# Performance work log

Measured on AMD Instinct MI355X. Metric: run time of the kernel, lower is better.

## Reference

```python
"""Hybrid streaming encoder trunk: one inference step for two request groups sharing weights.

Per layer (pre-RMSNorm, adaLN shift/scale/gate from the per-sequence conditioning c):
  token-mixing sub-layer: one combined input projection of the modulated input feeds two
  parallel branches -- stick-breaking attention (8 heads x 64, no positional encoding,
  strictly causal) and an mLSTM matrix memory (4 heads x 128, causal width-4 depthwise conv
  + SiLU on the q/k path, exponential input gate, sigmoid forget gate, running-max
  stabiliser, chunkwise-parallel form with CHUNK=64) -- each branch is projected to D_MODEL,
  merged by per-channel sigmoid gates computed from the input, then one output projection
  and an adaLN-gated residual add;
  channel-mixing sub-layer: SwiGLU FFN with an adaLN-gated residual add.
One final RMSNorm.

Inputs
  x_prompt (BATCH, SEQ, D_MODEL), x_sample (DEC_BATCH, DEC_SEQ, D_MODEL)
  c_prompt (BATCH, D_MODEL), c_sample (DEC_BATCH, D_MODEL)
  cache_sb_k, cache_sb_v (DEPTH, DEC_BATCH, PAST_LEN, SB_HEADS, SB_HEAD_DIM)
  state_mlstm_C (DEPTH, DEC_BATCH, ML_HEADS, ML_HEAD_DIM, ML_HEAD_DIM)   [value dim, key dim]
  state_mlstm_n (DEPTH, DEC_BATCH, ML_HEADS, ML_HEAD_DIM)
  state_mlstm_m (DEPTH, DEC_BATCH, ML_HEADS)          (stabilised: true C = C * exp(m))
  state_conv    (DEPTH, DEC_BATCH, CONV_W - 1, 2 * ML_WIDTH)  last pre-conv q/k rows
  weights (leading DEPTH axis, except final_g)
Output tuple
  (y_prompt (BATCH, SEQ, D_MODEL), y_sample (DEC_BATCH, DEC_SEQ, D_MODEL),
   k_prompt, v_prompt (DEPTH, BATCH, SEQ, SB_HEADS, SB_HEAD_DIM),
   C_prompt (DEPTH, BATCH, ML_HEADS, ML_HEAD_DIM, ML_HEAD_DIM), n_prompt (DEPTH, BATCH, ML_HEADS, ML_HEAD_DIM),
   m_prompt (DEPTH, BATCH, ML_HEADS), conv_prompt (DEPTH, BATCH, CONV_W - 1, 2 * ML_WIDTH),
   k_sample, v_sample (DEPTH, DEC_BATCH, DEC_SEQ, SB_HEADS, SB_HEAD_DIM),
   C_sample, n_sample, m_sample, conv_sample (DEPTH, DEC_BATCH, ...))
"""
import math
import jax, jax.numpy as jnp
from jax import lax
import numpy as np

D_MODEL = 1024
BATCH = 8
SEQ = 2048
DEPTH = 1
DEC_BATCH = 16
DEC_SEQ = 64
PAST_LEN = 1024

CHUNK = 64
Q_BLOCK = 128
SB_HEADS = 8
SB_HEAD_DIM = 64
SB_WIDTH = SB_HEADS * SB_HEAD_DIM
ML_HEADS = 4
ML_HEAD_DIM = 128
ML_WIDTH = ML_HEADS * ML_HEAD_DIM
CONV_W = 4
D_FF = -(-8 * D_MODEL // (3 * 256)) * 256
EPS = 1e-6
IN_SPLITS = (SB_WIDTH, SB_WIDTH, SB_WIDTH,
             2 * ML_WIDTH,
             ML_WIDTH, ML_WIDTH,
             ML_HEADS, ML_HEADS,
             D_MODEL, D_MODEL)
IN_WIDTH = 3 * SB_WIDTH + 4 * ML_WIDTH + 2 * ML_HEADS + 2 * D_MODEL


def _rmsnorm(x, g):
    xf = x.astype(jnp.float32)
    y = xf * lax.rsqrt(jnp.mean(xf * xf, axis=-1, keepdims=True) + EPS) * g.astype(jnp.float32)
    return y.astype(x.dtype)


def _stick_breaking(q, k, v, q_start):
    B, L, H, dh = q.shape
    T = k.shape[1]
    blk = min(Q_BLOCK, L)
    nb = L // blk
    qb = jnp.moveaxis(q.reshape(B, nb, blk, H, dh), 1, 0)
    pos = (q_start + jnp.arange(L)).reshape(nb, blk)
    k_pos = jnp.arange(T)
    scale = 1.0 / math.sqrt(dh)

    def one_block(args):
        qi, pi = args
        z = jnp.einsum('bqhd,bkhd->bhqk', qi, k).astype(jnp.float32) * scale
        mask = k_pos[None, :] < pi[:, None]
        log_1mb = jnp.where(mask, jax.nn.log_sigmoid(-z), 0.0)
        tail = lax.cumsum(log_1mb, axis=3, reverse=True) - log_1mb
        a = jnp.where(mask, jnp.exp(jax.nn.log_sigmoid(z) + tail), 0.0)
        return jnp.einsum('bhqk,bkhd->bqhd', a.astype(v.dtype), v)

    out = lax.map(one_block, (qb, pos))
    return jnp.moveaxis(out, 0, 1).reshape(B, L, H * dh)


def _mlstm_chunk(carry, inp):
    C, n, m = carry
    q, k, v, log_i, log_f = inp
    L = q.shape[2]
    b = jnp.cumsum(log_f, axis=-1)
    tril = jnp.tril(jnp.ones((L, L), bool))
    d_log = b[..., :, None] - b[..., None, :] + log_i[..., None, :]
    d_log = jnp.where(tril, d_log, -jnp.inf)
    inter = b + m[..., None]
    m_t = jnp.maximum(inter, jnp.max(d_log, axis=-1))
    w_intra = jnp.exp(d_log - m_t[..., None])
    w_inter = jnp.exp(inter - m_t)
    s = jnp.einsum('bhtd,bhsd->bhts', q, k) * w_intra
    num = jnp.einsum('bhts,bhsd->bhtd', s, v) + w_inter[..., None] * jnp.einsum('bhvk,bhtk->bhtv', C, q)
    den = jnp.sum(s, axis=-1) + w_inter * jnp.einsum('bhk,bhtk->bht', n, q)
    h = num / jnp.maximum(jnp.abs(den), jnp.exp(-m_t))[..., None]
    b_last = b[..., -1]
    g = b_last[..., None] - b + log_i
    m_new = jnp.maximum(b_last + m, jnp.max(g, axis=-1))
    wg = jnp.exp(g - m_new[..., None])
    decay = jnp.exp(b_last + m - m_new)
    C_new = decay[..., None, None] * C + jnp.einsum('bhs,bhsv,bhsk->bhvk', wg, v, k)
    n_new = decay[..., None] * n + jnp.einsum('bhs,bhsk->bhk', wg, k)
    return (C_new, n_new, m_new), h


def _to_chunks(a, n_chunks, csz):
    B, H = a.shape[:2]
    a = a.reshape((B, H, n_chunks, csz) + a.shape[3:])
    return jnp.moveaxis(a, 2, 0)


def _mlstm(q, k, v, log_i, log_f, C0, n0, m0):
    B, L, H, d = q.shape
    f32 = jnp.float32
    qh, kh, vh = (jnp.swapaxes(a.astype(f32), 1, 2) for a in (q, k, v))
    li, lf = (jnp.swapaxes(a.astype(f32), 1, 2) for a in (log_i, log_f))
    csz = min(CHUNK, L)
    nc = L // csz
    xs = tuple(_to_chunks(a, nc, csz) for a in (qh, kh, vh, li, lf))
    carry0 = (C0.astype(f32), n0.astype(f32), m0.astype(f32))
    (C1, n1, m1), hs = lax.scan(_mlstm_chunk, carry0, xs)
    h = jnp.moveaxis(hs, 0, 2).reshape(B, H, L, d)
    return jnp.swapaxes(h, 1, 2), C1, n1, m1


def _layer(x, c, sb_k_past, sb_v_past, C0, n0, m0, conv0,
           norm1_g, norm2_g, w_ada, b_ada, w_in, b_if, w_conv, b_conv, ml_norm_g,
           w_a, w_b, w_out, w_ff_gate, w_ff_up, w_ff_down):
    B, L, _ = x.shape
    q_start = sb_k_past.shape[1]
    mod = jax.nn.silu(c) @ w_ada + b_ada
    sh1, sc1, g1, sh2, sc2, g2 = jnp.split(mod[:, None, :], 6, axis=-1)

    u = _rmsnorm(x, norm1_g) * (1 + sc1) + sh1
    proj = u @ w_in
    idx = np.cumsum(IN_SPLITS)[:-1]
    sq, sk, sv, mqk_pre, mv, mo, mi, mf, ga, gb = jnp.split(proj, idx, axis=-1)

    k_new = sk.reshape(B, L, SB_HEADS, SB_HEAD_DIM)
    v_new = sv.reshape(B, L, SB_HEADS, SB_HEAD_DIM)
    k_all = jnp.concatenate([sb_k_past.astype(k_new.dtype), k_new], axis=1)
    v_all = jnp.concatenate([sb_v_past.astype(v_new.dtype), v_new], axis=1)
    y_a = _stick_breaking(sq.reshape(B, L, SB_HEADS, SB_HEAD_DIM), k_all, v_all, q_start)

    xpad = jnp.concatenate([conv0.astype(mqk_pre.dtype), mqk_pre], axis=1)
    conv = b_conv + sum(xpad[:, j:j + L, :] * w_conv[j] for j in range(CONV_W))
    conv = jax.nn.silu(conv)
    conv_new = xpad[:, L:, :]
    mq, mk = jnp.split(conv, 2, axis=-1)
    mq = mq.reshape(B, L, ML_HEADS, ML_HEAD_DIM)
    mk = mk.reshape(B, L, ML_HEADS, ML_HEAD_DIM) * (1.0 / math.sqrt(ML_HEAD_DIM))
    mvh = mv.reshape(B, L, ML_HEADS, ML_HEAD_DIM)
    log_i = (mi + b_if[:ML_HEADS]).astype(jnp.float32)
    log_f = jax.nn.log_sigmoid((mf + b_if[ML_HEADS:]).astype(jnp.float32))
    h, C1, n1, m1 = _mlstm(mq, mk, mvh, log_i, log_f, C0, n0, m0)
    h = h * lax.rsqrt(jnp.mean(h * h, axis=-1, keepdims=True) + EPS)
    h = (h.reshape(B, L, ML_WIDTH) * ml_norm_g.astype(jnp.float32)).astype(x.dtype)
    y_b = jax.nn.sigmoid(mo) * h

    merged = jax.nn.sigmoid(ga) * (y_a @ w_a) + jax.nn.sigmoid(gb) * (y_b @ w_b)
    x = x + g1 * (merged @ w_out)

    u2 = _rmsnorm(x, norm2_g) * (1 + sc2) + sh2
    x = x + g2 * ((jax.nn.silu(u2 @ w_ff_gate) * (u2 @ w_ff_up)) @ w_ff_down)
    return x, (k_new, v_new, C1, n1, m1, conv_new)


def setup_inputs(seed: int = 0) -> dict:
    key = jax.random.key(seed)
    ks = iter(jax.random.split(key, 40))
    f32 = jnp.float32

    def nrm(shape, scale):
        return jax.random.normal(next(ks), shape, f32) * scale

    def gain(shape):
        return 1.0 + nrm(shape, 0.02)

    b_if = jnp.concatenate([nrm((DEPTH, ML_HEADS), 0.1),
                            jnp.linspace(3.0, 6.0, ML_HEADS, dtype=f32)[None, :] + nrm((DEPTH, ML_HEADS), 0.1)], axis=-1)
    return {
        'x_prompt': nrm((BATCH, SEQ, D_MODEL), 1.0),
        'x_sample': nrm((DEC_BATCH, DEC_SEQ, D_MODEL), 1.0),
        'c_prompt': nrm((BATCH, D_MODEL), 1.0),
        'c_sample': nrm((DEC_BATCH, D_MODEL), 1.0),
        'cache_sb_k': nrm((DEPTH, DEC_BATCH, PAST_LEN, SB_HEADS, SB_HEAD_DIM), 1.0),
        'cache_sb_v': nrm((DEPTH, DEC_BATCH, PAST_LEN, SB_HEADS, SB_HEAD_DIM), 1.0),
        'state_mlstm_C': nrm((DEPTH, DEC_BATCH, ML_HEADS, ML_HEAD_DIM, ML_HEAD_DIM), 0.3),
        'state_mlstm_n': nrm((DEPTH, DEC_BATCH, ML_HEADS, ML_HEAD_DIM), 0.3),
        'state_mlstm_m': nrm((DEPTH, DEC_BATCH, ML_HEADS), 1.0),
        'state_conv': nrm((DEPTH, DEC_BATCH, CONV_W - 1, 2 * ML_WIDTH), 1.0),
        'norm1_g': gain((DEPTH, D_MODEL)),
        'norm2_g': gain((DEPTH, D_MODEL)),
        'w_ada': nrm((DEPTH, D_MODEL, 6 * D_MODEL), 0.5 * D_MODEL ** -0.5),
        'b_ada': nrm((DEPTH, 6 * D_MODEL), 0.02),
        'w_in': nrm((DEPTH, D_MODEL, IN_WIDTH), D_MODEL ** -0.5),
        'b_if': b_if,
        'w_conv': nrm((DEPTH, CONV_W, 2 * ML_WIDTH), CONV_W ** -0.5),
        'b_conv': nrm((DEPTH, 2 * ML_WIDTH), 0.02),
        'ml_norm_g': gain((DEPTH, ML_WIDTH)),
        'w_a': nrm((DEPTH, SB_WIDTH, D_MODEL), SB_WIDTH ** -0.5),
        'w_b': nrm((DEPTH, ML_WIDTH, D_MODEL), ML_WIDTH ** -0.5),
        'w_out': nrm((DEPTH, D_MODEL, D_MODEL), D_MODEL ** -0.5),
        'w_ff_gate': nrm((DEPTH, D_MODEL, D_FF), D_MODEL ** -0.5),
        'w_ff_up': nrm((DEPTH, D_MODEL, D_FF), D_MODEL ** -0.5),
        'w_ff_down': nrm((DEPTH, D_FF, D_MODEL), D_FF ** -0.5),
        'final_g': gain((D_MODEL,)),
    }


def reference(x_prompt, x_sample, c_prompt, c_sample, cache_sb_k, cache_sb_v,
              state_mlstm_C, state_mlstm_n, state_mlstm_m, state_conv,
              norm1_g, norm2_g, w_ada, b_ada, w_in, b_if, w_conv, b_conv, ml_norm_g,
              w_a, w_b, w_out, w_ff_gate, w_ff_up, w_ff_down, final_g):
    f32 = jnp.float32
    bp = x_prompt.shape[0]
    hp, hs = x_prompt, x_sample
    p_states, s_states = [], []
    for l in range(DEPTH):
        params = (norm1_g[l], norm2_g[l], w_ada[l], b_ada[l], w_in[l], b_if[l], w_conv[l], b_conv[l],
                  ml_norm_g[l], w_a[l], w_b[l], w_out[l], w_ff_gate[l], w_ff_up[l], w_ff_down[l])
        empty_kv = jnp.zeros((bp, 0, SB_HEADS, SB_HEAD_DIM), x_prompt.dtype)
        hp, sp = _layer(hp, c_prompt, empty_kv, empty_kv,
                        jnp.zeros((bp, ML_HEADS, ML_HEAD_DIM, ML_HEAD_DIM), f32),
                        jnp.zeros((bp, ML_HEADS, ML_HEAD_DIM), f32),
                        jnp.zeros((bp, ML_HEADS), f32),
                        jnp.zeros((bp, CONV_W - 1, 2 * ML_WIDTH), x_prompt.dtype),
                        *params)
        hs, ss = _layer(hs, c_sample, cache_sb_k[l], cache_sb_v[l], state_mlstm_C[l],
                        state_mlstm_n[l], state_mlstm_m[l], state_conv[l], *params)
        p_states.append(sp)
        s_states.append(ss)
    y_prompt = _rmsnorm(hp, final_g)
    y_sample = _rmsnorm(hs, final_g)
    pk, pv, pC, pn, pm, pconv = (jnp.stack([st[i] for st in p_states]) for i in range(6))
    sk, sv, sC, sn, sm, sconv = (jnp.stack([st[i] for st in s_states]) for i in range(6))
    return (y_prompt, y_sample, pk, pv, pC, pn, pm, pconv, sk, sv, sC, sn, sm, sconv)
```

## Files before the change

### kernel.hip

```cpp
#include <hip/hip_runtime.h>
#include <hip/hip_cooperative_groups.h>
#include <stdint.h>
#include <stdio.h>
namespace cg = cooperative_groups;

#ifndef ONE_LAUNCH
#define ONE_LAUNCH 1
#endif

typedef unsigned short bf16_t;
using bf16x8 = __attribute__((ext_vector_type(8))) short;
using f32x4 = __attribute__((ext_vector_type(4))) float;

#define NTHREADS 512
#define LDS_BYTES 131072
constexpr int kNP = 16384;
constexpr int kT = 17408;
constexpr int kINW = 5640;

struct Params {
  const float *x_prompt, *x_sample, *c_prompt, *c_sample, *cache_k, *cache_v, *st_C, *st_n, *st_m, *st_conv;
  const float *norm1_g, *norm2_g, *w_ada, *b_ada, *w_in, *b_if, *w_conv, *b_conv, *ml_norm_g, *w_a, *w_b, *w_out,
      *w_gate, *w_up, *w_down, *final_g;
  float* out;
  bf16_t *Wt_in, *Wt_a, *Wt_b, *Wt_out, *Wt_gu, *Wt_down;
  float *wg, *modp, *modf;
  bf16_t *U, *Qb, *Kp, *Ks, *VTp, *VTs, *MQK, *MVTp, *MVTs, *SO, *GA, *GB;
  float *GI, *LF, *GV, *DENc;
  bf16_t *Qc, *KTc, *SWc;
  bf16_t *YA, *YB, *MER;
  float* X1;
  bf16_t* HFF;
  unsigned* counter;
};

constexpr size_t O_YP = 0;
constexpr size_t O_YS = O_YP + 16777216;
constexpr size_t O_KP = O_YS + 1048576;
constexpr size_t O_VP = O_KP + 8388608;
constexpr size_t O_CP = O_VP + 8388608;
constexpr size_t O_NP = O_CP + 524288;
constexpr size_t O_MP = O_NP + 4096;
constexpr size_t O_CVP = O_MP + 32;
constexpr size_t O_KS = O_CVP + 24576;
constexpr size_t O_VS = O_KS + 524288;
constexpr size_t O_CS = O_VS + 524288;
constexpr size_t O_NS = O_CS + 1048576;
constexpr size_t O_MS = O_NS + 8192;
constexpr size_t O_CVS = O_MS + 64;

typedef __bf16 hwbf16x2_t __attribute__((ext_vector_type(2)));
typedef float hwf32x2_t __attribute__((ext_vector_type(2)));
__device__ __forceinline__ bf16_t f2bf(float f) {
  __bf16 r = (__bf16)f;
  return __builtin_bit_cast(unsigned short, r);
}
__device__ __forceinline__ float bf2f(bf16_t h) { return __uint_as_float(((unsigned)h) << 16); }
__device__ __forceinline__ unsigned pack2(float a, float b) {
  hwf32x2_t v = {a, b};
  hwbf16x2_t r = __builtin_convertvector(v, hwbf16x2_t);
  return __builtin_bit_cast(unsigned, r);
}
__device__ __forceinline__ float sigm(float x) { return __builtin_amdgcn_rcpf(1.0f + __expf(-x)); }
__device__ __forceinline__ float silu(float x) { return x * __builtin_amdgcn_rcpf(1.0f + __expf(-x)); }
__device__ __forceinline__ float logsig(float x) { return fminf(x, 0.f) - __logf(1.0f + __expf(-fabsf(x))); }
__device__ __forceinline__ float wave_sum(float v) {
#pragma unroll
  for (int o = 32; o > 0; o >>= 1) v += __shfl_xor(v, o);
  return v;
}
__device__ __forceinline__ float wave_max(float v) {
#pragma unroll
  for (int o = 32; o > 0; o >>= 1) v = fmaxf(v, __shfl_xor(v, o));
  return v;
}
__device__ __forceinline__ int seq_of(int row) { return row < kNP ? (row >> 11) : 8 + ((row - kNP) >> 6); }
__device__ __forceinline__ const float* xrow(const Params& p, int row) {
  return row < kNP ? p.x_prompt + (size_t)row * 1024 : p.x_sample + (size_t)(row - kNP) * 1024;
}
__device__ __forceinline__ int launder_tid() {
  int t = threadIdx.x;
  asm volatile("" : "+v"(t));
  return t;
}
__device__ __forceinline__ bf16x8 lds8(const void* p) { return *(const bf16x8*)p; }
#define MFMA(a, b, c) __builtin_amdgcn_mfma_f32_16x16x32_bf16(a, b, c, 0, 0, 0)

__device__ __forceinline__ void glds16(const void* g, void* l) {
  __builtin_amdgcn_global_load_lds((const unsigned*)g, (unsigned*)l, 16, 0, 0);
}
__device__ __forceinline__ void gemm_stage(const bf16_t* __restrict__ A, int lda, const bf16_t* __restrict__ B, int ldb,
                                           int k0, char* st) {
  const int tid = launder_tid();
#pragma unroll
  for (int i = 0; i < 4; i++) {
    int b = tid + i * 512;
    int row = b >> 3;
    int ch = (b & 7) ^ (row & 7);
    glds16(A + (size_t)row * lda + k0 + ch * 8, st + b * 16);
  }
#pragma unroll
  for (int i = 0; i < 2; i++) {
    int b = tid + i * 512;
    int row = b >> 3;
    int ch = (b & 7) ^ (row & 7);
    glds16(B + (size_t)row * ldb + k0 + ch * 8, st + 32768 + b * 16);
  }
}
__device__ __forceinline__ void gemm_mainloop(const bf16_t* __restrict__ A, int lda, const bf16_t* __restrict__ B,
                                              int ldb, int K, char* smem, f32x4 (&acc)[4][4]) {
  const int tid = launder_tid(), lane = tid & 63, w = tid >> 6, wr = w >> 1, wc = w & 1;
  const int fr = lane & 15, fq = lane >> 4;
  const int nt = K >> 6;
  __syncthreads();
  gemm_stage(A, lda, B, ldb, 0, smem);
  for (int t = 0; t < nt; t++) {
    asm volatile("s_waitcnt vmcnt(0)" ::: "memory");
    __syncthreads();
    if (t + 1 < nt) gemm_stage(A, lda, B, ldb, (t + 1) << 6, smem + ((t + 1) & 1) * 49152);
    const char* sa = smem + (t & 1) * 49152;
    const char* sb = sa + 32768;
#pragma unroll
    for (int ks = 0; ks < 2; ks++) {
      bf16x8 af[4], bfr[4];
      const int ch = ((ks * 4 + fq) ^ (fr & 7)) * 16;
#pragma unroll
      for (int m = 0; m < 4; m++) af[m] = lds8(sa + (wr * 64 + m * 16 + fr) * 128 + ch);
#pragma unroll
      for (int n = 0; n < 4; n++) bfr[n] = lds8(sb + (wc * 64 + n * 16 + fr) * 128 + ch);
#pragma unroll
      for (int m = 0; m < 4; m++)
#pragma unroll
        for (int n = 0; n < 4; n++) acc[m][n] = MFMA(af[m], bfr[n], acc[m][n]);
    }
  }
}
__device__ __forceinline__ void tile_map(int tile, int MT, int NT, int& mt, int& nt) {
  int per = 8 * NT;
  int g = tile / per, r = tile - g * per;
  int gsz = min(8, MT - g * 8);
  mt = g * 8 + r % gsz;
  nt = r / gsz;
}
__device__ __forceinline__ void zero_acc(f32x4 (&acc)[4][4]) {
#pragma unroll
  for (int m = 0; m < 4; m++)
#pragma unroll
    for (int n = 0; n < 4; n++) acc[m][n] = (f32x4){0.f, 0.f, 0.f, 0.f};
}

__device__ void transpose_tile(const float* __restrict__ src, int lds_, bf16_t* __restrict__ dst, int ldd, int k0,
                               int nbase, int mode, char* smem) {
  float* tl = (float*)smem;
  const int tid = launder_tid();
  __syncthreads();
#pragma unroll
  for (int i = 0; i < 2; i++) {
    int idx = tid + i * 512;
    int k = idx >> 4, n4 = (idx & 15) * 4;
    float4 v = *(const float4*)(src + (size_t)k * lds_ + n4);
    tl[k * 65 + n4 + 0] = v.x;
    tl[k * 65 + n4 + 1] = v.y;
    tl[k * 65 + n4 + 2] = v.z;
    tl[k * 65 + n4 + 3] = v.w;
  }
  __syncthreads();
  int n = tid >> 3, kc = (tid & 7) * 8;
  float v[8];
#pragma unroll
  for (int e = 0; e < 8; e++) v[e] = tl[(kc + e) * 65 + n];
  int nrow = (mode == 0) ? (nbase + n) : (nbase + (n >> 5) * 64 + (n & 31));
  uint4 o;
  o.x = pack2(v[0], v[1]);
  o.y = pack2(v[2], v[3]);
  o.z = pack2(v[4], v[5]);
  o.w = pack2(v[6], v[7]);
  *(uint4*)(dst + (size_t)nrow * ldd + k0 + kc) = o;
}

constexpr int A_MOD = 96;
constexpr int A_WT = 4032;
constexpr int A_VC = 2048;
constexpr int A_KC = 256;
constexpr int A_PAD = 128;
constexpr int A_MISC = 1;
constexpr int A_TOTAL = A_MOD + A_WT + A_VC + A_KC + A_PAD + A_MISC;

__device__ void phase_a(const Params& p, char* smem) {
  const int tid = launder_tid();
  for (int task = blockIdx.x; task < A_TOTAL; task += gridDim.x) {
    int id = task;
    if (id < A_MOD) {
      int cgp = id % 12, ks = id / 12;
      float* sc = (float*)smem;
      __syncthreads();
      for (int i = tid; i < 24 * 128; i += 512) {
        int s = i >> 7, kk = i & 127, k = ks * 128 + kk;
        float cv = s < 8 ? p.c_prompt[s * 1024 + k] : p.c_sample[(s - 8) * 1024 + k];
        sc[i] = silu(cv);
      }
      __syncthreads();
      int col = cgp * 512 + tid;
      float acc[24];
#pragma unroll
      for (int s = 0; s < 24; s++) acc[s] = 0.f;
      const float* wp = p.w_ada + (size_t)(ks * 128) * 6144 + col;
#pragma unroll 8
      for (int kk = 0; kk < 128; kk++) {
        float wv = wp[(size_t)kk * 6144];
#pragma unroll
        for (int s = 0; s < 24; s++) acc[s] += sc[s * 128 + kk] * wv;
      }
#pragma unroll
      for (int s = 0; s < 24; s++) p.modp[(size_t)(ks * 24 + s) * 6144 + col] = acc[s];
      continue;
    }
    id -= A_MOD;
    if (id < A_WT) {
      if (id < 1408) {
        int kt = id / 88, nt = id % 88;
        int scol = nt < 56 ? nt * 64 : 3592 + (nt - 56) * 64;
        int drow = nt < 56 ? nt * 64 : 3584 + (nt - 56) * 64;
        transpose_tile(p.w_in + (size_t)kt * 64 * kINW + scol, kINW, p.Wt_in, 1024, kt * 64, drow, 0, smem);
      } else if (id < 1536) {
        int i2 = id - 1408, kt = i2 / 16, nt = i2 % 16;
        transpose_tile(p.w_a + (size_t)kt * 64 * 1024 + nt * 64, 1024, p.Wt_a, 512, kt * 64, nt * 64, 0, smem);
      } else if (id < 1664) {
        int i2 = id - 1536, kt = i2 / 16, nt = i2 % 16;
        transpose_tile(p.w_b + (size_t)kt * 64 * 1024 + nt * 64, 1024, p.Wt_b, 512, kt * 64, nt * 64, 0, smem);
      } else if (id < 1920) {
        int i2 = id - 1664, kt = i2 / 16, nt = i2 % 16;
        transpose_tile(p.w_out + (size_t)kt * 64 * 1024 + nt * 64, 1024, p.Wt_out, 1024, kt * 64, nt * 64, 0, smem);
      } else if (id < 2624) {
        int i2 = id - 1920, kt = i2 / 44, nt = i2 % 44;
        transpose_tile(p.w_gate + (size_t)kt * 64 * 2816 + nt * 64, 2816, p.Wt_gu, 1024, kt * 64, nt * 128, 1, smem);
      } else if (id < 3328) {
        int i2 = id - 2624, kt = i2 / 44, nt = i2 % 44;
        transpose_tile(p.w_up + (size_t)kt * 64 * 2816 + nt * 64, 2816, p.Wt_gu, 1024, kt * 64, nt * 128 + 32, 1, smem);
      } else {
        int i2 = id - 3328, kt = i2 / 16, nt = i2 % 16;
        transpose_tile(p.w_down + (size_t)kt * 64 * 1024 + nt * 64, 1024, p.Wt_down, 2816, kt * 64, nt * 64, 0, smem);
      }
      continue;
    }
    id -= A_WT;
    if (id < A_VC) {
      int bh = id >> 4, jt = id & 15;
      int b = bh >> 3, h = bh & 7;
      transpose_tile(p.cache_v + ((size_t)(b * 1024 + jt * 64) * 8 + h) * 64, 512, p.VTs + (size_t)bh * 64 * 1152, 1152,
                     jt * 64, 0, 0, smem);
      continue;
    }
    id -= A_VC;
    if (id < A_KC) {
      int b = id >> 4, jb = id & 15;
#pragma unroll
      for (int it = 0; it < 8; it++) {
        int g = tid + it * 512;
        int j = g >> 6, col = (g & 63) * 8;
        int h = col >> 6, d = col & 63;
        const float* src = p.cache_k + ((size_t)(b * 1024 + jb * 64 + j)) * 512 + col;
        float4 v0 = *(const float4*)src, v1 = *(const float4*)(src + 4);
        uint4 o;
        o.x = pack2(v0.x, v0.y);
        o.y = pack2(v0.z, v0.w);
        o.z = pack2(v1.x, v1.y);
        o.w = pack2(v1.z, v1.w);
        *(uint4*)(p.Ks + ((size_t)((b * 8 + h) * 1152 + jb * 64 + j)) * 64 + d) = o;
      }
      continue;
    }
    id -= A_KC;
    if (id < A_PAD) {
      int bh = id;
      uint4 z = {0u, 0u, 0u, 0u};
      *(uint4*)(p.Ks + ((size_t)bh * 1152 + 1088) * 64 + tid * 8) = z;
      int d = tid >> 3, chn = tid & 7;
      *(uint4*)(p.VTs + ((size_t)bh * 64 + d) * 1152 + 1088 + chn * 8) = z;
      continue;
    }
    for (int i = tid; i < 8192; i += 512) {
      int g = i >> 10, k = i & 1023;
      p.wg[i] = p.w_in[(size_t)k * kINW + 3584 + g];
    }
    if (tid < 8) p.counter[tid] = 0u;
  }
}

__device__ void norm_task(const Params& p, int task, int which, char* smem) {
  float* sm_scale = (float*)smem;
  float* sm_shift = sm_scale + 1024;
  const int tid = launder_tid(), lane = tid & 63, w = tid >> 6;
  const int row0 = task * 32;
  const int seq = seq_of(row0);
  const float* g = which ? p.norm2_g : p.norm1_g;
  const int sh_off = which ? 3072 : 0, sc_off = which ? 4096 : 1024;
  __syncthreads();
  for (int c = tid; c < 1024; c += 512) {
    float sh, sc;
    if (which == 0) {
      sh = p.b_ada[sh_off + c];
      sc = p.b_ada[sc_off + c];
#pragma unroll
      for (int ks = 0; ks < 8; ks++) {
        sh += p.modp[(size_t)(ks * 24 + seq) * 6144 + sh_off + c];
        sc += p.modp[(size_t)(ks * 24 + seq) * 6144 + sc_off + c];
      }
    } else {
      sh = p.modf[seq * 6144 + sh_off + c];
      sc = p.modf[seq * 6144 + sc_off + c];
    }
    sm_scale[c] = g[c] * (1.0f + sc);
    sm_shift[c] = sh;
  }
  __syncthreads();
  for (int i = 0; i < 4; i++) {
    int row = row0 + w * 4 + i;
    const float* xr = which ? (p.X1 + (size_t)row * 1024) : xrow(p, row);
    float4 v[4];
    float ss = 0.f;
#pragma unroll
    for (int j = 0; j < 4; j++) {
      v[j] = *(const float4*)(xr + j * 256 + lane * 4);
      ss += v[j].x * v[j].x + v[j].y * v[j].y + v[j].z * v[j].z + v[j].w * v[j].w;
    }
    ss = wave_sum(ss);
    float rstd = rsqrtf(ss * (1.0f / 1024.0f) + 1e-6f);
#pragma unroll
    for (int j = 0; j < 4; j++) {
      int c = j * 256 + lane * 4;
      float4 sc = *(const float4*)(sm_scale + c), sh = *(const float4*)(sm_shift + c);
      v[j].x = v[j].x * rstd * sc.x + sh.x;
      v[j].y = v[j].y * rstd * sc.y + sh.y;
      v[j].z = v[j].z * rstd * sc.z + sh.z;
      v[j].w = v[j].w * rstd * sc.w + sh.w;
      uint2 o;
      o.x = pack2(v[j].x, v[j].y);
      o.y = pack2(v[j].z, v[j].w);
      *(uint2*)(p.U + (size_t)row * 1024 + c) = o;
    }
    if (which == 0) {
      float gv[8];
#pragma unroll
      for (int gi = 0; gi < 8; gi++) {
        float a = 0.f;
#pragma unroll
        for (int j = 0; j < 4; j++) {
          float4 wv = *(const float4*)(p.wg + gi * 1024 + j * 256 + lane * 4);
          a += v[j].x * wv.x + v[j].y * wv.y + v[j].z * wv.z + v[j].w * wv.w;
        }
        gv[gi] = wave_sum(a);
      }
      if (lane == 0) {
#pragma unroll
        for (int h = 0; h < 4; h++) {
          p.GI[row * 4 + h] = gv[h] + p.b_if[h];
          p.LF[row * 4 + h] = logsig(gv[4 + h] + p.b_if[4 + h]);
        }
      }
    }
  }
}
__device__ void phase_b(const Params& p, char* smem) {
  const int NTASK = kT / 32;
  for (int task = blockIdx.x; task < NTASK + 288; task += gridDim.x) {
    if (task < NTASK) {
      norm_task(p, task, 0, smem);
    } else {
      int i = (task - NTASK) * 512 + threadIdx.x;
      int s = i / 6144, c = i - s * 6144;
      float a = p.b_ada[c];
#pragma unroll
      for (int ks = 0; ks < 8; ks++) a += p.modp[(size_t)(ks * 24 + s) * 6144 + c];
      p.modf[i] = a;
    }
  }
}
__device__ void phase_g(const Params& p, char* smem) {
  for (int task = blockIdx.x; task < kT / 32; task += gridDim.x) norm_task(p, task, 1, smem);
}

__device__ void gate_task(const Params& p, int seq, int h, char* smem);
__device__ void phase_c(const Params& p, char* smem) {
  const int MT = 68, NT = 44;
  const int tid = launder_tid(), lane = tid & 63, w = tid >> 6, wr = w >> 1, wc = w & 1, fr = lane & 15, fq = lane >> 4;
  for (int item = blockIdx.x; item < 96 + MT * NT; item += gridDim.x) {
    if (item < 96) {
      if (item < 32) gate_task(p, item >> 2, item & 3, smem);
      else gate_task(p, 8 + ((item - 32) >> 2), item & 3, smem);
      continue;
    }
    const int tile = item - 96;
    int mt, nt;
    tile_map(tile, MT, NT, mt, nt);
    f32x4 acc[4][4];
    zero_acc(acc);
    gemm_mainloop(p.U + (size_t)mt * 256 * 1024, 1024, p.Wt_in + (size_t)nt * 128 * 1024, 1024, 1024, smem, acc);
    const int rbase = mt * 256 + wr * 64;
    const int seq = seq_of(rbase);
    const bool isp = seq < 8;
    const int sb = seq - 8;
    const int srow0 = isp ? seq * 2048 : kNP + sb * 64;
    const int L = isp ? 2048 : 64;
    const int cbase = nt * 128 + wc * 64;
    const int tb = rbase - srow0;
#pragma unroll
    for (int m = 0; m < 4; m++) {
#pragma unroll
      for (int n = 0; n < 4; n++) {
        const int col = cbase + n * 16 + fr;
        const int t4 = tb + m * 16 + fq * 4;
        const int row4 = rbase + m * 16 + fq * 4;
        f32x4 v = acc[m][n];
        if (cbase < 512) {
#pragma unroll
          for (int r = 0; r < 4; r++) p.Qb[(size_t)(row4 + r) * 512 + col] = f2bf(v[r]);
        } else if (cbase < 1024) {
          const int c = col - 512, h = c >> 6, d = c & 63;
          float* o = isp ? p.out + O_KP + (size_t)row4 * 512 + c : p.out + O_KS + (size_t)(row4 - kNP) * 512 + c;
          bf16_t* kb = isp ? p.Kp + ((size_t)(seq * 8 + h) * 2048 + t4) * 64 + d
                           : p.Ks + ((size_t)(sb * 8 + h) * 1152 + 1024 + t4) * 64 + d;
#pragma unroll
          for (int r = 0; r < 4; r++) {
            o[r * 512] = v[r];
            kb[r * 64] = f2bf(v[r]);
          }
        } else if (cbase < 1536) {
          const int c = col - 1024, h = c >> 6, d = c & 63;
          float* o = isp ? p.out + O_VP + (size_t)row4 * 512 + c : p.out + O_VS + (size_t)(row4 - kNP) * 512 + c;
#pragma unroll
          for (int r = 0; r < 4; r++) o[r * 512] = v[r];
          bf16_t* vt = isp ? p.VTp + ((size_t)(seq * 8 + h) * 64 + d) * 2048 + t4
                           : p.VTs + ((size_t)(sb * 8 + h) * 64 + d) * 1152 + 1024 + t4;
          uint2 pk;
          pk.x = pack2(v[0], v[1]);
          pk.y = pack2(v[2], v[3]);
          *(uint2*)vt = pk;
        } else if (cbase < 2560) {
          const int c = col - 1536;
#pragma unroll
          for (int r = 0; r < 4; r++) {
            p.MQK[(size_t)(row4 + r) * 1024 + c] = f2bf(v[r]);
            int t = t4 + r;
            if (t >= L - 3) {
              float* o = isp ? p.out + O_CVP + (size_t)(seq * 3 + (t - (L - 3))) * 1024 + c
                             : p.out + O_CVS + (size_t)(sb * 3 + (t - (L - 3))) * 1024 + c;
              *o = v[r];
            }
          }
        } else if (cbase < 3072) {
          const int c = col - 2560, h = c >> 7, d = c & 127;
          bf16_t* vt = isp ? p.MVTp + ((size_t)(seq * 4 + h) * 128 + d) * 2048 + t4
                           : p.MVTs + ((size_t)(sb * 4 + h) * 128 + d) * 64 + t4;
          uint2 pk;
          pk.x = pack2(v[0], v[1]);
          pk.y = pack2(v[2], v[3]);
          *(uint2*)vt = pk;
        } else if (cbase < 3584) {
          const int c = col - 3072;
#pragma unroll
          for (int r = 0; r < 4; r++) p.SO[(size_t)(row4 + r) * 512 + c] = f2bf(sigm(v[r]));
        } else if (cbase < 4608) {
          const int c = col - 3584;
#pragma unroll
          for (int r = 0; r < 4; r++) p.GA[(size_t)(row4 + r) * 1024 + c] = f2bf(sigm(v[r]));
        } else {
          const int c = col - 4608;
#pragma unroll
          for (int r = 0; r < 4; r++) p.GB[(size_t)(row4 + r) * 1024 + c] = f2bf(sigm(v[r]));
        }
      }
    }
  }
}

__device__ __forceinline__ void lds_barrier() { asm volatile("s_waitcnt lgkmcnt(0)\n\ts_barrier" ::: "memory"); }
__device__ void attn_task(const Params& p, int seq, int h, int qt, char* smem) {
  const int tid = launder_tid(), lane = tid & 63, w = tid >> 6, fr = lane & 15, fq = lane >> 4;
  const bool isp = seq < 8;
  const int sb = seq - 8;
  const int past = isp ? 0 : 1024;
  const int Tlen = isp ? 2048 : 1152;
  const int row0 = (isp ? seq * 2048 : kNP + sb * 64) + qt * 64;
  const int p0 = past + qt * 64;
  const bf16_t* Kb = isp ? p.Kp + (size_t)(seq * 8 + h) * 2048 * 64 : p.Ks + (size_t)(sb * 8 + h) * 1152 * 64;
  const bf16_t* VT = isp ? p.VTp + (size_t)(seq * 8 + h) * 64 * 2048 : p.VTs + (size_t)(sb * 8 + h) * 64 * 1152;
  bf16_t* sQ = (bf16_t*)smem;
  bf16_t* sK = sQ + 64 * 72;
  bf16_t* sVT = sK + 128 * 72;
  bf16_t* sP = sVT + 64 * 136;
  float* sZ = (float*)(sP + 64 * 136);
  int* sFlag = (int*)(sZ + 64 * 132);

  __syncthreads();
  {
    int r = tid >> 3, chn = tid & 7;
    uint4 q = *(const uint4*)(p.Qb + (size_t)(row0 + r) * 512 + h * 64 + chn * 8);
    *(uint4*)(sQ + r * 72 + chn * 8) = q;
  }
  const int kt_d = (p0 + 62) >> 7;
  const int ki0 = tid, ki1 = tid + 512;
  const bf16_t* kptr0 = Kb + (size_t)(ki0 >> 3) * 64 + (ki0 & 7) * 8;
  const bf16_t* kptr1 = Kb + (size_t)(ki1 >> 3) * 64 + (ki1 & 7) * 8;
  const bf16_t* vptr0 = VT + (size_t)(ki0 >> 4) * Tlen + (ki0 & 15) * 8;
  const bf16_t* vptr1 = VT + (size_t)(ki1 >> 4) * Tlen + (ki1 & 15) * 8;
  uint4 kr0 = *(const uint4*)(kptr0 + (size_t)kt_d * 8192);
  uint4 kr1 = *(const uint4*)(kptr1 + (size_t)kt_d * 8192);
  uint4 vr0 = *(const uint4*)(vptr0 + kt_d * 128);
  uint4 vr1 = *(const uint4*)(vptr1 + kt_d * 128);
  float R = 0.f;
  f32x4 oacc[2];
  oacc[0] = (f32x4){0.f, 0.f, 0.f, 0.f};
  oacc[1] = (f32x4){0.f, 0.f, 0.f, 0.f};
  const int mf = w & 3;
  for (int kt = kt_d; kt >= 0; kt--) {
    lds_barrier();
    *(uint4*)(sK + (ki0 >> 3) * 72 + (ki0 & 7) * 8) = kr0;
    *(uint4*)(sK + (ki1 >> 3) * 72 + (ki1 & 7) * 8) = kr1;
    *(uint4*)(sVT + (ki0 >> 4) * 136 + (ki0 & 15) * 8) = vr0;
    *(uint4*)(sVT + (ki1 >> 4) * 136 + (ki1 & 15) * 8) = vr1;
    if (tid == 0) *sFlag = 0;
    lds_barrier();
    if (kt > 0) {
      kr0 = *(const uint4*)(kptr0 + (size_t)(kt - 1) * 8192);
      kr1 = *(const uint4*)(kptr1 + (size_t)(kt - 1) * 8192);
      vr0 = *(const uint4*)(vptr0 + (kt - 1) * 128);
      vr1 = *(const uint4*)(vptr1 + (kt - 1) * 128);
    }
    {
      const int nf0 = (w >> 2) * 4;
      bf16x8 a0 = lds8(sQ + (mf * 16 + fr) * 72 + fq * 8);
      bf16x8 a1 = lds8(sQ + (mf * 16 + fr) * 72 + 32 + fq * 8);
#pragma unroll
      for (int n = 0; n < 4; n++) {
        bf16x8 b0 = lds8(sK + ((nf0 + n) * 16 + fr) * 72 + fq * 8);
        bf16x8 b1 = lds8(sK + ((nf0 + n) * 16 + fr) * 72 + 32 + fq * 8);
        f32x4 s = (f32x4){0.f, 0.f, 0.f, 0.f};
        s = MFMA(a0, b0, s);
        s = MFMA(a1, b1, s);
#pragma unroll
        for (int r = 0; r < 4; r++) sZ[(mf * 16 + fq * 4 + r) * 132 + (nf0 + n) * 16 + fr] = s[r] * 0.125f;
      }
    }
    lds_barrier();
    {
      const int row = tid >> 3, part = tid & 7;
      const int pos = p0 + row;
      const int j0 = kt * 128 + part * 16;
      float z[16], ls[16];
#pragma unroll
      for (int i4 = 0; i4 < 4; i4++) {
        float4 t4 = *(const float4*)(sZ + row * 132 + part * 16 + i4 * 4);
        z[i4 * 4 + 0] = t4.x;
        z[i4 * 4 + 1] = t4.y;
        z[i4 * 4 + 2] = t4.z;
        z[i4 * 4 + 3] = t4.w;
      }
      float run = 0.f;
      float tl[16];
#pragma unroll
      for (int i = 15; i >= 0; i--) {
        bool valid = (j0 + i) < pos;
        float l = valid ? -(fmaxf(z[i], 0.f) + __logf(1.0f + __expf(-fabsf(z[i])))) : 0.f;
        ls[i] = l;
        tl[i] = run;
        run += l;
      }
      float incl = run;
#pragma unroll
      for (int dlt = 1; dlt < 8; dlt <<= 1) {
        float t = __shfl_down(incl, dlt, 8);
        if (part + dlt < 8) incl += t;
      }
      float excl = incl - run;
      float tot = __shfl(incl, 0, 8);
      float base = R + excl;
      unsigned pk[8];
#pragma unroll
      for (int i = 0; i < 16; i += 2) {
        bool v0 = (j0 + i) < pos, v1 = (j0 + i + 1) < pos;
        float a0 = v0 ? __expf(z[i] + ls[i] + tl[i] + base) : 0.f;
        float a1 = v1 ? __expf(z[i + 1] + ls[i + 1] + tl[i + 1] + base) : 0.f;
        pk[i >> 1] = pack2(a0, a1);
      }
      *(uint4*)(sP + row * 136 + part * 16) = (uint4){pk[0], pk[1], pk[2], pk[3]};
      *(uint4*)(sP + row * 136 + part * 16 + 8) = (uint4){pk[4], pk[5], pk[6], pk[7]};
      R += tot;
      if (R > -110.f) *sFlag = 1;
    }
    lds_barrier();
    const int more = *sFlag;
    {
      const int nf0 = (w >> 2) * 2;
#pragma unroll
      for (int ks = 0; ks < 4; ks++) {
        bf16x8 a = lds8(sP + (mf * 16 + fr) * 136 + ks * 32 + fq * 8);
#pragma unroll
        for (int n = 0; n < 2; n++) {
          bf16x8 b = lds8(sVT + ((nf0 + n) * 16 + fr) * 136 + ks * 32 + fq * 8);
          oacc[n] = MFMA(a, b, oacc[n]);
        }
      }
    }
    if (!more) break;
  }
  {
    const int nf0 = (w >> 2) * 2;
#pragma unroll
    for (int n = 0; n < 2; n++)
#pragma unroll
      for (int r = 0; r < 4; r++)
        p.YA[(size_t)(row0 + mf * 16 + fq * 4 + r) * 512 + h * 64 + (nf0 + n) * 16 + fr] = f2bf(oacc[n][r]);
  }
}


__device__ void gate_task(const Params& p, int seq, int h, char* smem) {
  const int tid = launder_tid(), lane = tid & 63, w = tid >> 6;
  const bool isp = seq < 8;
  const int sb = seq - 8;
  const int nchunks = isp ? 32 : 1;
  const int grow0 = isp ? seq * 2048 : kNP + sb * 64;
  float* gv = p.GV + (size_t)(isp ? (seq * 4 + h) * 32 : 1024 + sb * 4 + h) * 384;
  float* sBl = (float*)smem;
  float* sG = sBl + 32;
  float* sM = sG + 32;
  __syncthreads();
  float b_[4], as_[4], pm_[4], g_[4];
#pragma unroll
  for (int i = 0; i < 4; i++) {
    const int c = w + i * 8;
    b_[i] = 0.f; as_[i] = 0.f; pm_[i] = 0.f; g_[i] = 0.f;
    if (c < nchunks) {
      const int row = grow0 + c * 64 + lane;
      float li = p.GI[row * 4 + h], lf = p.LF[row * 4 + h];
      float b = lf;
#pragma unroll
      for (int d = 1; d < 64; d <<= 1) {
        float t_ = __shfl_up(b, d);
        if (lane >= d) b += t_;
      }
      float a_s = li - b;
      float pm = a_s;
#pragma unroll
      for (int d = 1; d < 64; d <<= 1) {
        float t_ = __shfl_up(pm, d);
        if (lane >= d) pm = fmaxf(pm, t_);
      }
      float blast = __shfl(b, 63);
      float g = blast - b + li;
      float G = wave_max(g);
      b_[i] = b; as_[i] = a_s; pm_[i] = pm; g_[i] = g;
      if (lane == 0) {
        sBl[c] = blast;
        sG[c] = G;
      }
    }
  }
  __syncthreads();
  if (tid == 0) {
    float m = isp ? 0.f : p.st_m[sb * 4 + h];
    for (int c = 0; c < nchunks; c++) {
      sM[c] = m;
      m = fmaxf(sBl[c] + m, sG[c]);
    }
    sM[nchunks] = m;
    if (isp) p.out[O_MP + seq * 4 + h] = m;
    else p.out[O_MS + sb * 4 + h] = m;
  }
  __syncthreads();
#pragma unroll
  for (int i = 0; i < 4; i++) {
    const int c = w + i * 8;
    if (c < nchunks) {
      const float m_run = sM[c], m_new = sM[c + 1];
      const float mt = b_[i] + fmaxf(m_run, pm_[i]);
      float* o = gv + (size_t)c * 384;
      o[lane] = b_[i] - mt;
      o[64 + lane] = as_[i];
      o[128 + lane] = __expf(b_[i] + m_run - mt);
      o[192 + lane] = __expf(g_[i] - m_new);
      o[256 + lane] = __expf(-mt);
      if (lane == 0) o[320] = __expf(sBl[c] + m_run - m_new);
    }
  }
}

__device__ void mlpre_task(const Params& p, int seq, int h, int c, char* smem) {
  const bool isp = seq < 8;
  const int sb = seq - 8;
  const int grow0 = isp ? seq * 2048 : kNP + sb * 64;
  const int t0 = c * 64;
  const int cid = isp ? (seq * 4 + h) * 32 + c : 1024 + sb * 4 + h;
  bf16_t* sQ = (bf16_t*)smem;
  bf16_t* sK = sQ + 64 * 136;
  bf16_t* sKT = sK + 64 * 136;
  bf16_t* sSw = sKT + 128 * 72;
  float* sF = (float*)(sSw + 64 * 72);
  float* sV = sF;
  float* sDen = sF + 384;
  float* sCw = sF + 448;
  const float* sBt = sV;
  const float* sAs = sV + 64;
  const float* sWg = sV + 192;
  __syncthreads();
  uint4 xr0, xr1, xr2, xr3, xr4, xr5, xr6;
  {
    const int tid = launder_tid();
    for (int i = tid; i < 1280; i += 512) {
      int j = i >> 8, cc = i & 255;
      int gch = (cc >= 128 ? 512 : 0) + h * 128 + (cc & 127);
      sCw[i] = (j < 4) ? p.w_conv[j * 1024 + gch] : p.b_conv[gch];
    }
    if (tid < 384) sV[tid] = p.GV[(size_t)cid * 384 + tid];
    if (tid < 64) sDen[tid] = 0.f;
    const int rb_ = tid >> 5, cgp_ = tid & 31;
    const int ch_ = (cgp_ >= 16 ? 512 : 0) + h * 128 + (cgp_ & 15) * 8;
    const int tb0 = t0 + rb_ * 4 - 3;
    const bf16_t* xp = p.MQK + (size_t)(grow0 + tb0) * 1024 + ch_;
#define LDX(i, dst)                                                                                           \
  if (tb0 + i >= 0) dst = *(const uint4*)(xp + (size_t)i * 1024);                                             \
  else if (isp) dst = (uint4){0u, 0u, 0u, 0u};                                                                \
  else {                                                                                                      \
    const float* s0 = p.st_conv + (size_t)(sb * 3 + (tb0 + i + 3)) * 1024 + ch_;                              \
    dst = (uint4){pack2(s0[0], s0[1]), pack2(s0[2], s0[3]), pack2(s0[4], s0[5]), pack2(s0[6], s0[7])};        \
  }
    LDX(0, xr0) LDX(1, xr1) LDX(2, xr2)
#undef LDX
    xr3 = *(const uint4*)(xp + (size_t)3 * 1024);
    xr4 = *(const uint4*)(xp + (size_t)4 * 1024);
    xr5 = *(const uint4*)(xp + (size_t)5 * 1024);
    xr6 = *(const uint4*)(xp + (size_t)6 * 1024);
  }
  __syncthreads();
  {
    const int tid = launder_tid();
    const int rb = tid >> 5, cgp = tid & 31;
    const bool isk = cgp >= 16;
    float o0[8], o1[8], o2[8], o3[8];
    {
      const float* cwp = sCw + cgp * 8;
      float4 b0 = *(const float4*)(cwp + 1024), b1 = *(const float4*)(cwp + 1028);
      o0[0] = b0.x; o0[1] = b0.y; o0[2] = b0.z; o0[3] = b0.w; o0[4] = b1.x; o0[5] = b1.y; o0[6] = b1.z; o0[7] = b1.w;
#pragma unroll
      for (int e = 0; e < 8; e++) { o1[e] = o0[e]; o2[e] = o0[e]; o3[e] = o0[e]; }
#define FMAW(j, o, x) { float4 a0 = *(const float4*)(cwp + j * 256), a1 = *(const float4*)(cwp + j * 256 + 4); \
  o[0] += a0.x * x[0]; o[1] += a0.y * x[1]; o[2] += a0.z * x[2]; o[3] += a0.w * x[3];                              \
  o[4] += a1.x * x[4]; o[5] += a1.y * x[5]; o[6] += a1.z * x[6]; o[7] += a1.w * x[7]; }
#define UNP(xv, x) float x[8]; x[0] = __uint_as_float(xv.x << 16); x[1] = __uint_as_float(xv.x & 0xffff0000u); \
  x[2] = __uint_as_float(xv.y << 16); x[3] = __uint_as_float(xv.y & 0xffff0000u);                             \
  x[4] = __uint_as_float(xv.z << 16); x[5] = __uint_as_float(xv.z & 0xffff0000u);                             \
  x[6] = __uint_as_float(xv.w << 16); x[7] = __uint_as_float(xv.w & 0xffff0000u);
      { UNP(xr0, x) FMAW(0, o0, x) }
      { UNP(xr1, x) FMAW(1, o0, x) FMAW(0, o1, x) }
      { UNP(xr2, x) FMAW(2, o0, x) FMAW(1, o1, x) FMAW(0, o2, x) }
      { UNP(xr3, x) FMAW(3, o0, x) FMAW(2, o1, x) FMAW(1, o2, x) FMAW(0, o3, x) }
      { UNP(xr4, x) FMAW(3, o1, x) FMAW(2, o2, x) FMAW(1, o3, x) }
      { UNP(xr5, x) FMAW(3, o2, x) FMAW(2, o3, x) }
      { UNP(xr6, x) FMAW(3, o3, x) }
#undef FMAW
#undef UNP
    }
    const float ksc = isk ? 0.08838834764831845f : 1.0f;
#pragma unroll
    for (int e = 0; e < 8; e++) {
      o0[e] = silu(o0[e]) * ksc; o1[e] = silu(o1[e]) * ksc; o2[e] = silu(o2[e]) * ksc; o3[e] = silu(o3[e]) * ksc;
    }
    bf16_t* dstp = (isk ? sK + (cgp - 16) * 8 : sQ + cgp * 8) + (rb * 4) * 136;
    *(uint4*)(dstp) = (uint4){pack2(o0[0], o0[1]), pack2(o0[2], o0[3]), pack2(o0[4], o0[5]), pack2(o0[6], o0[7])};
    *(uint4*)(dstp + 136) = (uint4){pack2(o1[0], o1[1]), pack2(o1[2], o1[3]), pack2(o1[4], o1[5]), pack2(o1[6], o1[7])};
    *(uint4*)(dstp + 272) = (uint4){pack2(o2[0], o2[1]), pack2(o2[2], o2[3]), pack2(o2[4], o2[5]), pack2(o2[6], o2[7])};
    *(uint4*)(dstp + 408) = (uint4){pack2(o3[0], o3[1]), pack2(o3[2], o3[3]), pack2(o3[4], o3[5]), pack2(o3[6], o3[7])};
    if (isk) {
      float g0 = sWg[rb * 4], g1 = sWg[rb * 4 + 1], g2 = sWg[rb * 4 + 2], g3 = sWg[rb * 4 + 3];
#pragma unroll
      for (int e = 0; e < 8; e++) {
        uint2 pk;
        pk.x = pack2(o0[e] * g0, o1[e] * g1);
        pk.y = pack2(o2[e] * g2, o3[e] * g3);
        *(uint2*)(sKT + ((cgp - 16) * 8 + e) * 72 + rb * 4) = pk;
      }
    }
  }
  __syncthreads();
  {
    const int tid = launder_tid(), lane = tid & 63, w = tid >> 6, fr = lane & 15, fq = lane >> 4;
    const int mf = w >> 1, nf0 = (w & 1) * 2;
    f32x4 sa[2];
    sa[0] = (f32x4){0.f, 0.f, 0.f, 0.f};
    sa[1] = (f32x4){0.f, 0.f, 0.f, 0.f};
#pragma unroll
    for (int ks = 0; ks < 4; ks++) {
      bf16x8 a = lds8(sQ + (mf * 16 + fr) * 136 + ks * 32 + fq * 8);
#pragma unroll
      for (int n = 0; n < 2; n++) {
        bf16x8 b = lds8(sK + ((nf0 + n) * 16 + fr) * 136 + ks * 32 + fq * 8);
        sa[n] = MFMA(a, b, sa[n]);
      }
    }
#pragma unroll
    for (int r = 0; r < 4; r++) {
      const int t = mf * 16 + fq * 4 + r;
      const float bt = sBt[t];
      float rs = 0.f;
#pragma unroll
      for (int n = 0; n < 2; n++) {
        const int s = (nf0 + n) * 16 + fr;
        float wgt = (s <= t) ? __expf(bt + sAs[s]) : 0.f;
        float v = sa[n][r] * wgt;
        rs += v;
        sSw[t * 72 + s] = f2bf(v);
      }
      rs += __shfl_xor(rs, 1);
      rs += __shfl_xor(rs, 2);
      rs += __shfl_xor(rs, 4);
      rs += __shfl_xor(rs, 8);
      if (fr == 0) atomicAdd(&sDen[t], rs);
    }
  }
  __syncthreads();
  {
    const int tid = launder_tid();
    bf16_t* qo = p.Qc + (size_t)cid * 8192;
    bf16_t* ko = p.KTc + (size_t)cid * 8192;
    bf16_t* so = p.SWc + (size_t)cid * 4096;
    *(uint4*)(qo + tid * 8) = *(const uint4*)(sQ + (tid >> 4) * 136 + (tid & 15) * 8);
    *(uint4*)(qo + 4096 + tid * 8) = *(const uint4*)(sQ + (32 + (tid >> 4)) * 136 + (tid & 15) * 8);
    *(uint4*)(ko + tid * 8) = *(const uint4*)(sKT + (tid >> 3) * 72 + (tid & 7) * 8);
    *(uint4*)(ko + 4096 + tid * 8) = *(const uint4*)(sKT + (64 + (tid >> 3)) * 72 + (tid & 7) * 8);
    *(uint4*)(so + tid * 8) = *(const uint4*)(sSw + (tid >> 3) * 72 + (tid & 7) * 8);
    if (tid < 64) p.DENc[(size_t)cid * 64 + tid] = sDen[tid];
  }
}

__device__ void mlstm_task(const Params& p, int seq, int h, char* smem) {
  const bool isp = seq < 8;
  const int sb = seq - 8;
  const int L = isp ? 2048 : 64;
  const int nchunks = L >> 6;
  const int grow0 = isp ? seq * 2048 : kNP + sb * 64;
  const int cid0 = isp ? (seq * 4 + h) * 32 : 1024 + sb * 4 + h;
  const bf16_t* MVT = isp ? p.MVTp + (size_t)(seq * 4 + h) * 128 * 2048 : p.MVTs + (size_t)(sb * 4 + h) * 128 * 64;
  bf16_t* sQ = (bf16_t*)smem;
  bf16_t* sH = sQ + 64 * 136;
  bf16_t* sKT = sH + 64 * 136;
  bf16_t* sVT = sKT + 128 * 72;
  bf16_t* sCb = sVT + 128 * 72;
  bf16_t* sSw = sCb + 128 * 136;
  float* sF = (float*)(sSw + 64 * 72);
  float* sVec = sF;
  float* sNq = sF + 512;
  float* sSS = sF + 576;
  float* sN = sF + 640;

  __syncthreads();
  f32x4 Cacc[8];
  {
    const int tid = launder_tid(), lane = tid & 63, w = tid >> 6, fr = lane & 15, fq = lane >> 4;
    if (isp) {
#pragma unroll
      for (int n = 0; n < 8; n++) Cacc[n] = (f32x4){0.f, 0.f, 0.f, 0.f};
      if (tid < 128) sN[tid] = 0.f;
    } else {
      const float* C0 = p.st_C + (size_t)(sb * 4 + h) * 16384;
#pragma unroll
      for (int n = 0; n < 8; n++)
#pragma unroll
        for (int r = 0; r < 4; r++) Cacc[n][r] = C0[(w * 16 + fq * 4 + r) * 128 + n * 16 + fr];
      if (tid < 128) sN[tid] = p.st_n[(sb * 4 + h) * 128 + tid];
    }
#pragma unroll
    for (int n = 0; n < 8; n++)
#pragma unroll
      for (int r = 0; r < 4; r++) sCb[(w * 16 + fq * 4 + r) * 136 + n * 16 + fr] = f2bf(Cacc[n][r]);
  }
  float mg0, mg1, mg2, mg3;
  {
    const int tid = launder_tid(), lane = tid & 63, w = tid >> 6, fr = lane & 15;
    const int cidx = h * 128 + (w >> 2) * 64 + fr;
    mg0 = p.ml_norm_g[cidx];
    mg1 = p.ml_norm_g[cidx + 16];
    mg2 = p.ml_norm_g[cidx + 32];
    mg3 = p.ml_norm_g[cidx + 48];
  }
  uint4 q0, q1, k0, k1, v0, v1, sw0;
  float gwi = 0.f, gem = 0.f, gden = 0.f, gdec = 0.f;
#define LOAD_CHUNK(C)                                                                         \
  {                                                                                           \
    const int tid_ = launder_tid();                                                           \
    const size_t cid_ = (size_t)(cid0 + (C));                                                 \
    const bf16_t* qp = p.Qc + cid_ * 8192 + tid_ * 8;                                         \
    const bf16_t* kp = p.KTc + cid_ * 8192 + tid_ * 8;                                        \
    q0 = *(const uint4*)qp;                                                                   \
    q1 = *(const uint4*)(qp + 4096);                                                          \
    k0 = *(const uint4*)kp;                                                                   \
    k1 = *(const uint4*)(kp + 4096);                                                          \
    sw0 = *(const uint4*)(p.SWc + cid_ * 4096 + tid_ * 8);                                    \
    v0 = *(const uint4*)(MVT + (size_t)(tid_ >> 3) * L + (C) * 64 + (tid_ & 7) * 8);          \
    v1 = *(const uint4*)(MVT + (size_t)((tid_ + 512) >> 3) * L + (C) * 64 + (tid_ & 7) * 8);  \
    if (tid_ < 64) {                                                                          \
      gwi = p.GV[cid_ * 384 + 128 + tid_];                                                    \
      gem = p.GV[cid_ * 384 + 256 + tid_];                                                    \
      gden = p.DENc[cid_ * 64 + tid_];                                                        \
      gdec = p.GV[cid_ * 384 + 320];                                                          \
    }                                                                                         \
  }
  LOAD_CHUNK(0)
  lds_barrier();

  for (int c = 0; c < nchunks; c++) {
    const int t0 = c * 64;
    float* sV = sVec + (c & 1) * 256;
    const float* sNo = sN + (c & 1) * 128;
    float* sNn = sN + ((c + 1) & 1) * 128;
    uint4 so0, so1;
    {
      const int tid = launder_tid();
      *(uint4*)(sQ + (tid >> 4) * 136 + (tid & 15) * 8) = q0;
      *(uint4*)(sQ + (32 + (tid >> 4)) * 136 + (tid & 15) * 8) = q1;
      *(uint4*)(sKT + (tid >> 3) * 72 + (tid & 7) * 8) = k0;
      *(uint4*)(sKT + (64 + (tid >> 3)) * 72 + (tid & 7) * 8) = k1;
      *(uint4*)(sVT + (tid >> 3) * 72 + (tid & 7) * 8) = v0;
      *(uint4*)(sVT + (64 + (tid >> 3)) * 72 + (tid & 7) * 8) = v1;
      *(uint4*)(sSw + (tid >> 3) * 72 + (tid & 7) * 8) = sw0;
      float decay = gdec;
      if (tid < 64) {
        sV[tid] = gwi;
        sV[64 + tid] = gem;
        sV[128 + tid] = gden;
        sSS[tid] = 0.f;
        if (tid == 0) sV[192] = gdec;
      }
      decay = __shfl(decay, 0);
#define UNP8(VV, AR) float AR[8]; AR[0] = __uint_as_float(VV.x << 16); AR[1] = __uint_as_float(VV.x & 0xffff0000u); \
  AR[2] = __uint_as_float(VV.y << 16); AR[3] = __uint_as_float(VV.y & 0xffff0000u);                                 \
  AR[4] = __uint_as_float(VV.z << 16); AR[5] = __uint_as_float(VV.z & 0xffff0000u);                                 \
  AR[6] = __uint_as_float(VV.w << 16); AR[7] = __uint_as_float(VV.w & 0xffff0000u);
      {
        const float4 n0 = *(const float4*)(sNo + (tid & 15) * 8), n1 = *(const float4*)(sNo + (tid & 15) * 8 + 4);
        UNP8(q0, a)
        UNP8(q1, b)
        float d0 = a[0] * n0.x + a[1] * n0.y + a[2] * n0.z + a[3] * n0.w + a[4] * n1.x + a[5] * n1.y + a[6] * n1.z + a[7] * n1.w;
        float d1 = b[0] * n0.x + b[1] * n0.y + b[2] * n0.z + b[3] * n0.w + b[4] * n1.x + b[5] * n1.y + b[6] * n1.z + b[7] * n1.w;
#pragma unroll
        for (int o = 1; o < 16; o <<= 1) {
          d0 += __shfl_xor(d0, o);
          d1 += __shfl_xor(d1, o);
        }
        if ((tid & 15) == 0) {
          sNq[tid >> 4] = d0;
          sNq[32 + (tid >> 4)] = d1;
        }
      }
      {
        UNP8(k0, a)
        UNP8(k1, b)
        float d0 = ((a[0] + a[1]) + (a[2] + a[3])) + ((a[4] + a[5]) + (a[6] + a[7]));
        float d1 = ((b[0] + b[1]) + (b[2] + b[3])) + ((b[4] + b[5]) + (b[6] + b[7]));
#pragma unroll
        for (int o = 1; o < 8; o <<= 1) {
          d0 += __shfl_xor(d0, o);
          d1 += __shfl_xor(d1, o);
        }
        if ((tid & 7) == 0) {
          sNn[tid >> 3] = d0;
          sNn[64 + (tid >> 3)] = d1;
        }
      }
#undef UNP8
      {
        const bf16_t* sop = p.SO + (size_t)(grow0 + t0 + (tid >> 4)) * 512 + h * 128 + (tid & 15) * 8;
        so0 = *(const uint4*)sop;
        so1 = *(const uint4*)(sop + (size_t)32 * 512);
      }
    }
    if (c + 1 < nchunks) LOAD_CHUNK(c + 1)
    lds_barrier();
    f32x4 hacc[4];
    {
      const int tid = launder_tid(), lane = tid & 63, w = tid >> 6, fr = lane & 15, fq = lane >> 4;
      const int mf = w & 3, nf0 = (w >> 2) * 4;
      const float* sWi = sV;
      const float* sEm = sV + 64;
      const float* sDn = sV + 128;
#pragma unroll
      for (int n = 0; n < 4; n++) hacc[n] = (f32x4){0.f, 0.f, 0.f, 0.f};
#pragma unroll
      for (int ks = 0; ks < 4; ks++) {
        bf16x8 a = lds8(sQ + (mf * 16 + fr) * 136 + ks * 32 + fq * 8);
#pragma unroll
        for (int n = 0; n < 4; n++) {
          bf16x8 b = lds8(sCb + ((nf0 + n) * 16 + fr) * 136 + ks * 32 + fq * 8);
          hacc[n] = MFMA(a, b, hacc[n]);
        }
      }
#pragma unroll
      for (int r = 0; r < 4; r++) {
        float wi = sWi[mf * 16 + fq * 4 + r];
#pragma unroll
        for (int n = 0; n < 4; n++) hacc[n][r] *= wi;
      }
#pragma unroll
      for (int ks = 0; ks < 2; ks++) {
        bf16x8 a = lds8(sSw + (mf * 16 + fr) * 72 + ks * 32 + fq * 8);
#pragma unroll
        for (int n = 0; n < 4; n++) {
          bf16x8 b = lds8(sVT + ((nf0 + n) * 16 + fr) * 72 + ks * 32 + fq * 8);
          hacc[n] = MFMA(a, b, hacc[n]);
        }
      }
#pragma unroll
      for (int r = 0; r < 4; r++) {
        const int t = mf * 16 + fq * 4 + r;
        float den = sDn[t] + sWi[t] * sNq[t];
        float dn = fmaxf(fabsf(den), sEm[t]);
        float inv = __builtin_amdgcn_rcpf(dn);
        float ss = 0.f;
#pragma unroll
        for (int n = 0; n < 4; n++) {
          hacc[n][r] *= inv;
          ss += hacc[n][r] * hacc[n][r];
        }
        ss += __shfl_xor(ss, 1);
        ss += __shfl_xor(ss, 2);
        ss += __shfl_xor(ss, 4);
        ss += __shfl_xor(ss, 8);
        if (fr == 0) atomicAdd(&sSS[t], ss);
      }
    }
    lds_barrier();
    {
      const int tid = launder_tid(), lane = tid & 63, w = tid >> 6, fr = lane & 15, fq = lane >> 4;
      const int mf = w & 3, nf0 = (w >> 2) * 4;
#pragma unroll
      for (int r = 0; r < 4; r++) {
        const int t = mf * 16 + fq * 4 + r;
        const float rstd = rsqrtf(sSS[t] * (1.0f / 128.0f) + 1e-6f);
        bf16_t* hp = sH + t * 136 + nf0 * 16 + fr;
        hp[0] = f2bf(hacc[0][r] * rstd * mg0);
        hp[16] = f2bf(hacc[1][r] * rstd * mg1);
        hp[32] = f2bf(hacc[2][r] * rstd * mg2);
        hp[48] = f2bf(hacc[3][r] * rstd * mg3);
      }
      const float decay = sV[192];
#pragma unroll
      for (int n = 0; n < 8; n++) {
        Cacc[n][0] *= decay;
        Cacc[n][1] *= decay;
        Cacc[n][2] *= decay;
        Cacc[n][3] *= decay;
      }
#pragma unroll
      for (int ks = 0; ks < 2; ks++) {
        bf16x8 a = lds8(sVT + (w * 16 + fr) * 72 + ks * 32 + fq * 8);
#pragma unroll
        for (int n = 0; n < 8; n++) {
          bf16x8 b = lds8(sKT + (n * 16 + fr) * 72 + ks * 32 + fq * 8);
          Cacc[n] = MFMA(a, b, Cacc[n]);
        }
      }
#pragma unroll
      for (int n = 0; n < 8; n++)
#pragma unroll
        for (int r = 0; r < 4; r++) sCb[(w * 16 + fq * 4 + r) * 136 + n * 16 + fr] = f2bf(Cacc[n][r]);
      if (tid < 128) sNn[tid] = decay * sNo[tid] + sNn[tid];
    }
    lds_barrier();
    {
      const int tid = launder_tid();
      const int row = tid >> 4, c8 = (tid & 15) * 8;
      bf16_t* yp = p.YB + (size_t)(grow0 + t0 + row) * 512 + h * 128 + c8;
      uint4 h0 = *(const uint4*)(sH + row * 136 + c8);
      uint4 h1 = *(const uint4*)(sH + (row + 32) * 136 + c8);
#define MUL2(a, b) pack2(__uint_as_float((a) << 16) * __uint_as_float((b) << 16), \
                         __uint_as_float((a) & 0xffff0000u) * __uint_as_float((b) & 0xffff0000u))
      uint4 y0 = {MUL2(h0.x, so0.x), MUL2(h0.y, so0.y), MUL2(h0.z, so0.z), MUL2(h0.w, so0.w)};
      uint4 y1 = {MUL2(h1.x, so1.x), MUL2(h1.y, so1.y), MUL2(h1.z, so1.z), MUL2(h1.w, so1.w)};
#undef MUL2
      *(uint4*)yp = y0;
      *(uint4*)(yp + (size_t)32 * 512) = y1;
    }
  }
#undef LOAD_CHUNK
  lds_barrier();
  {
    const int tid = launder_tid(), lane = tid & 63, w = tid >> 6, fr = lane & 15, fq = lane >> 4;
    float* Cout = isp ? p.out + O_CP + (size_t)(seq * 4 + h) * 16384 : p.out + O_CS + (size_t)(sb * 4 + h) * 16384;
#pragma unroll
    for (int n = 0; n < 8; n++)
#pragma unroll
      for (int r = 0; r < 4; r++) Cout[(w * 16 + fq * 4 + r) * 128 + n * 16 + fr] = Cacc[n][r];
    float* nout = isp ? p.out + O_NP + (seq * 4 + h) * 128 : p.out + O_NS + (sb * 4 + h) * 128;
    if (tid < 128) nout[tid] = sN[(nchunks & 1) * 128 + tid];
  }
}

constexpr int D_ML_P = 32;
constexpr int D_AT_P = 2048;
constexpr int D_AT_S = 128;
constexpr int D_ML_S = 64;
constexpr int D_TOTAL = D_ML_P + D_AT_P + D_AT_S + D_ML_S;

__device__ void phase_d0(const Params& p, char* smem) {
  for (int item = blockIdx.x; item < 1088; item += gridDim.x) {
    if (item < 1024) mlpre_task(p, item >> 7, (item >> 5) & 3, item & 31, smem);
    else mlpre_task(p, 8 + ((item - 1024) >> 2), item & 3, 0, smem);
  }
}
__device__ void phase_d(const Params& p, char* smem, int cidx) {
  int* sTask = (int*)(smem + LDS_BYTES - 16);
  for (;;) {
    __syncthreads();
    if (threadIdx.x == 0) *sTask = (int)atomicAdd(p.counter + cidx, 1u);
    __syncthreads();
    int task = __builtin_amdgcn_readfirstlane(*sTask);
    if (task >= D_TOTAL) break;
    int kind, seq, h, qt = 0;
    if (task < D_ML_P) {
      kind = 0; seq = task >> 2; h = task & 3;
    } else if (task < D_ML_P + D_AT_P) {
      int t2 = task - D_ML_P;
      kind = 1; qt = 31 - (t2 >> 6); seq = (t2 & 63) >> 3; h = t2 & 7;
    } else if (task < D_ML_P + D_AT_P + D_AT_S) {
      int t2 = task - D_ML_P - D_AT_P;
      kind = 1; seq = 8 + (t2 >> 3); h = t2 & 7;
    } else {
      int t2 = task - D_ML_P - D_AT_P - D_AT_S;
      kind = 0; seq = 8 + (t2 >> 2); h = t2 & 3;
    }
    if (kind == 0) mlstm_task(p, seq, h, smem);
    else attn_task(p, seq, h, qt, smem);
  }
}

__device__ void phase_e(const Params& p, char* smem) {
  const int MT = 68, NT = 8;
  const int tid = launder_tid(), lane = tid & 63, w = tid >> 6, wr = w >> 1, wc = w & 1, fr = lane & 15, fq = lane >> 4;
  for (int tile = blockIdx.x; tile < MT * NT; tile += gridDim.x) {
    int mt, nt;
    tile_map(tile, MT, NT, mt, nt);
    f32x4 acc[4][4];
    uint2 res[4][4];
    zero_acc(acc);
    gemm_mainloop(p.YA + (size_t)mt * 256 * 512, 512, p.Wt_a + (size_t)nt * 128 * 512, 512, 512, smem, acc);
#pragma unroll
    for (int m = 0; m < 4; m++)
#pragma unroll
      for (int n = 0; n < 4; n++) {
        const int col = nt * 128 + wc * 64 + n * 16 + fr;
        const int row4 = mt * 256 + wr * 64 + m * 16 + fq * 4;
        const bf16_t* gp = p.GA + (size_t)row4 * 1024 + col;
        res[m][n].x = pack2(acc[m][n][0] * bf2f(gp[0]), acc[m][n][1] * bf2f(gp[1024]));
        res[m][n].y = pack2(acc[m][n][2] * bf2f(gp[2048]), acc[m][n][3] * bf2f(gp[3072]));
      }
    zero_acc(acc);
    gemm_mainloop(p.YB + (size_t)mt * 256 * 512, 512, p.Wt_b + (size_t)nt * 128 * 512, 512, 512, smem, acc);
#pragma unroll
    for (int m = 0; m < 4; m++)
#pragma unroll
      for (int n = 0; n < 4; n++) {
        const int col = nt * 128 + wc * 64 + n * 16 + fr;
        const int row4 = mt * 256 + wr * 64 + m * 16 + fq * 4;
        const bf16_t* gp = p.GB + (size_t)row4 * 1024 + col;
        bf16_t* mp = p.MER + (size_t)row4 * 1024 + col;
        mp[0] = f2bf(__uint_as_float(res[m][n].x << 16) + acc[m][n][0] * bf2f(gp[0]));
        mp[1024] = f2bf(__uint_as_float(res[m][n].x & 0xffff0000u) + acc[m][n][1] * bf2f(gp[1024]));
        mp[2048] = f2bf(__uint_as_float(res[m][n].y << 16) + acc[m][n][2] * bf2f(gp[2048]));
        mp[3072] = f2bf(__uint_as_float(res[m][n].y & 0xffff0000u) + acc[m][n][3] * bf2f(gp[3072]));
      }
  }
}
__device__ void phase_f(const Params& p, char* smem) {
  const int MT = 68, NT = 8;
  const int tid = launder_tid(), lane = tid & 63, w = tid >> 6, wr = w >> 1, wc = w & 1, fr = lane & 15, fq = lane >> 4;
  for (int tile = blockIdx.x; tile < MT * NT; tile += gridDim.x) {
    int mt, nt;
    tile_map(tile, MT, NT, mt, nt);
    f32x4 acc[4][4];
    zero_acc(acc);
    gemm_mainloop(p.MER + (size_t)mt * 256 * 1024, 1024, p.Wt_out + (size_t)nt * 128 * 1024, 1024, 1024, smem, acc);
    const int seq = seq_of(mt * 256 + wr * 64);
#pragma unroll
    for (int n = 0; n < 4; n++) {
      const int col = nt * 128 + wc * 64 + n * 16 + fr;
      const float g1 = p.modf[seq * 6144 + 2048 + col];
#pragma unroll
      for (int m = 0; m < 4; m++) {
        const int row4 = mt * 256 + wr * 64 + m * 16 + fq * 4;
#pragma unroll
        for (int r = 0; r < 4; r++) {
          const int row = row4 + r;
          p.X1[(size_t)row * 1024 + col] = xrow(p, row)[col] + g1 * acc[m][n][r];
        }
      }
    }
  }
}
__device__ void phase_h(const Params& p, char* smem) {
  const int MT = 68, NT = 44;
  const int tid = launder_tid(), lane = tid & 63, w = tid >> 6, wr = w >> 1, wc = w & 1, fr = lane & 15, fq = lane >> 4;
  for (int tile = blockIdx.x; tile < MT * NT; tile += gridDim.x) {
    int mt, nt;
    tile_map(tile, MT, NT, mt, nt);
    f32x4 acc[4][4];
    zero_acc(acc);
    gemm_mainloop(p.U + (size_t)mt * 256 * 1024, 1024, p.Wt_gu + (size_t)nt * 128 * 1024, 1024, 1024, smem, acc);
#pragma unroll
    for (int m = 0; m < 4; m++)
#pragma unroll
      for (int n = 0; n < 2; n++) {
        const int f = nt * 64 + wc * 32 + n * 16 + fr;
        const int row4 = mt * 256 + wr * 64 + m * 16 + fq * 4;
#pragma unroll
        for (int r = 0; r < 4; r++)
          p.HFF[(size_t)(row4 + r) * 2816 + f] = f2bf(silu(acc[m][n][r]) * acc[m][n + 2][r]);
      }
  }
}
__device__ void phase_i(const Params& p, char* smem) {
  const int MT = 68, NT = 8;
  const int tid = launder_tid(), lane = tid & 63, w = tid >> 6, wr = w >> 1, wc = w & 1, fr = lane & 15, fq = lane >> 4;
  for (int tile = blockIdx.x; tile < MT * NT; tile += gridDim.x) {
    int mt, nt;
    tile_map(tile, MT, NT, mt, nt);
    f32x4 acc[4][4];
    zero_acc(acc);
    gemm_mainloop(p.HFF + (size_t)mt * 256 * 2816, 2816, p.Wt_down + (size_t)nt * 128 * 2816, 2816, 2816, smem, acc);
    const int seq = seq_of(mt * 256 + wr * 64);
#pragma unroll
    for (int n = 0; n < 4; n++) {
      const int col = nt * 128 + wc * 64 + n * 16 + fr;
      const float g2 = p.modf[seq * 6144 + 5120 + col];
#pragma unroll
      for (int m = 0; m < 4; m++) {
        const int row4 = mt * 256 + wr * 64 + m * 16 + fq * 4;
#pragma unroll
        for (int r = 0; r < 4; r++) {
          float* px = p.X1 + (size_t)(row4 + r) * 1024 + col;
          *px = *px + g2 * acc[m][n][r];
        }
      }
    }
  }
}
__device__ void phase_j(const Params& p) {
  const int tid = launder_tid(), lane = tid & 63, w = tid >> 6;
  for (int rb = blockIdx.x; rb < kT / 8; rb += gridDim.x) {
    int row = rb * 8 + w;
    const float* xr = p.X1 + (size_t)row * 1024;
    float4 v[4];
    float ss = 0.f;
#pragma unroll
    for (int j = 0; j < 4; j++) {
      v[j] = *(const float4*)(xr + j * 256 + lane * 4);
      ss += v[j].x * v[j].x + v[j].y * v[j].y + v[j].z * v[j].z + v[j].w * v[j].w;
    }
    ss = wave_sum(ss);
    float rstd = rsqrtf(ss * (1.0f / 1024.0f) + 1e-6f);
    float* o = p.out + (row < kNP ? O_YP + (size_t)row * 1024 : O_YS + (size_t)(row - kNP) * 1024);
#pragma unroll
    for (int j = 0; j < 4; j++) {
      int c = j * 256 + lane * 4;
      float4 g = *(const float4*)(p.final_g + c);
      float4 r4;
      r4.x = v[j].x * rstd * g.x;
      r4.y = v[j].y * rstd * g.y;
      r4.z = v[j].z * rstd * g.z;
      r4.w = v[j].w * rstd * g.w;
      *(float4*)(o + c) = r4;
    }
  }
}

extern __shared__ __attribute__((aligned(16))) char dyn_smem[];

__device__ __forceinline__ void run_phase(const Params& p, int ph, char* smem) {
  switch (ph) {
    case 0: phase_a(p, smem); break;
    case 1: phase_b(p, smem); break;
    case 2: phase_c(p, smem); break;
    case 3: phase_d(p, smem, 0); break;
    case 10: phase_d0(p, smem); break;
    case 4: phase_e(p, smem); break;
    case 5: phase_f(p, smem); break;
    case 6: phase_g(p, smem); break;
    case 7: phase_h(p, smem); break;
    case 8: phase_i(p, smem); break;
    default: phase_j(p); break;
  }
}

#ifndef REP_A
#define REP_A 1
#endif
#ifndef REP_C
#define REP_C 1
#endif
#ifndef REP_D
#define REP_D 1
#endif
#ifndef REP_H
#define REP_H 1
#endif
#ifndef REP_E
#define REP_E 1
#endif
__global__ void __launch_bounds__(NTHREADS) mega_kernel(Params p) {
  cg::grid_group grid = cg::this_grid();
#pragma unroll 1
  for (int r = 0; r < REP_A; r++) {
    phase_a(p, dyn_smem);
    grid.sync();
  }
  phase_b(p, dyn_smem);
  grid.sync();
#pragma unroll 1
  for (int r = 0; r < REP_C; r++) {
    phase_c(p, dyn_smem);
    grid.sync();
  }
  phase_d0(p, dyn_smem);
  grid.sync();
#pragma unroll 1
  for (int r = 0; r < REP_D; r++) {
    phase_d(p, dyn_smem, r);
    grid.sync();
  }
#pragma unroll 1
  for (int r = 0; r < REP_E; r++) {
    phase_e(p, dyn_smem);
    grid.sync();
  }
  phase_f(p, dyn_smem);
  grid.sync();
  phase_g(p, dyn_smem);
  grid.sync();
#pragma unroll 1
  for (int r = 0; r < REP_H; r++) {
    phase_h(p, dyn_smem);
    grid.sync();
  }
  phase_i(p, dyn_smem);
  grid.sync();
  phase_j(p);
}
__global__ void __launch_bounds__(NTHREADS) phase_kernel(Params p, int ph) { run_phase(p, ph, dyn_smem); }

extern "C" void kernel_launch(void* const* d_in, const int* in_sizes, int n_in, void* d_out, int out_size, void* d_ws,
                              size_t ws_size, hipStream_t stream) {
  Params p{};
  const float** pin = (const float**)&p;
  for (int i = 0; i < 26; i++) pin[i] = (const float*)d_in[i];
  p.out = (float*)d_out;
  char* ws = (char*)d_ws;
  size_t off = 0;
  auto alloc = [&](size_t bytes) {
    char* r = ws + off;
    off += (bytes + 255) & ~(size_t)255;
    return r;
  };
  p.Wt_in = (bf16_t*)alloc((size_t)5632 * 1024 * 2);
  p.Wt_a = (bf16_t*)alloc((size_t)1024 * 512 * 2);
  p.Wt_b = (bf16_t*)alloc((size_t)1024 * 512 * 2);
  p.Wt_out = (bf16_t*)alloc((size_t)1024 * 1024 * 2);
  p.Wt_gu = (bf16_t*)alloc((size_t)5632 * 1024 * 2);
  p.Wt_down = (bf16_t*)alloc((size_t)1024 * 2816 * 2);
  p.wg = (float*)alloc(8192 * 4);
  p.modp = (float*)alloc((size_t)8 * 24 * 6144 * 4);
  p.modf = (float*)alloc((size_t)24 * 6144 * 4);
  p.U = (bf16_t*)alloc((size_t)kT * 1024 * 2);
  p.Qb = (bf16_t*)alloc((size_t)kT * 512 * 2);
  p.Kp = (bf16_t*)alloc((size_t)64 * 2048 * 64 * 2);
  p.Ks = (bf16_t*)alloc((size_t)128 * 1152 * 64 * 2);
  p.VTp = (bf16_t*)alloc((size_t)64 * 64 * 2048 * 2);
  p.VTs = (bf16_t*)alloc((size_t)128 * 64 * 1152 * 2);
  p.MQK = (bf16_t*)alloc((size_t)kT * 1024 * 2);
  p.MVTp = (bf16_t*)alloc((size_t)32 * 128 * 2048 * 2);
  p.MVTs = (bf16_t*)alloc((size_t)64 * 128 * 64 * 2);
  p.SO = (bf16_t*)alloc((size_t)kT * 512 * 2);
  p.GA = (bf16_t*)alloc((size_t)kT * 1024 * 2);
  p.GB = (bf16_t*)alloc((size_t)kT * 1024 * 2);
  p.GI = (float*)alloc((size_t)kT * 4 * 4);
  p.LF = (float*)alloc((size_t)kT * 4 * 4);
  p.GV = (float*)alloc((size_t)1088 * 384 * 4);
  p.DENc = (float*)alloc((size_t)1088 * 64 * 4);
  p.Qc = (bf16_t*)alloc((size_t)1088 * 8192 * 2);
  p.KTc = (bf16_t*)alloc((size_t)1088 * 8192 * 2);
  p.SWc = (bf16_t*)alloc((size_t)1088 * 4096 * 2);
  p.YA = (bf16_t*)alloc((size_t)kT * 512 * 2);
  p.YB = (bf16_t*)alloc((size_t)kT * 512 * 2);
  p.MER = (bf16_t*)alloc((size_t)kT * 1024 * 2);
  p.X1 = (float*)alloc((size_t)kT * 1024 * 4);
  p.HFF = (bf16_t*)alloc((size_t)kT * 2816 * 2);
  p.counter = (unsigned*)alloc(256);

#if ONE_LAUNCH
  static int grid_blocks = 0;
  if (!grid_blocks) {
    int dev = 0, cus = 0, per_cu = 0;
    hipGetDevice(&dev);
    hipDeviceGetAttribute(&cus, hipDeviceAttributeMultiprocessorCount, dev);
    hipFuncSetAttribute((const void*)mega_kernel, hipFuncAttributeMaxDynamicSharedMemorySize, LDS_BYTES);
    hipOccupancyMaxActiveBlocksPerMultiprocessor(&per_cu, mega_kernel, NTHREADS, LDS_BYTES);
    if (per_cu < 1) per_cu = 1;
    grid_blocks = cus * per_cu;
  }
  void* args[] = {&p};
  hipError_t e = hipLaunchCooperativeKernel((void*)mega_kernel, dim3(grid_blocks), dim3(NTHREADS), args, LDS_BYTES, stream);
  if (e != hipSuccess) fprintf(stderr, "cooperative launch failed: %s (grid %d)\n", hipGetErrorString(e), grid_blocks);
#else
  static int init = 0;
  if (!init) {
    hipFuncSetAttribute((const void*)phase_kernel, hipFuncAttributeMaxDynamicSharedMemorySize, LDS_BYTES);
    init = 1;
  }
  for (int ph = 0; ph < 10; ph++) phase_kernel<<<256, NTHREADS, LDS_BYTES, stream>>>(p, ph);
#endif
}
```

Baseline: 1.714 ms.

## Triple-buffer GEMM across tiles, batch weight transposes, use XCD-hierarchical grid barrier

The GEMM main loop moves to a three-stage LDS ring that prefetches two K-steps ahead and carries the prefetch into the block's next tile. It also changes the LDS swizzle, batches fragment loads before the MFMAs and raises wave priority around them. Weight and cache transposes now handle four tiles per task, the adaLN and norm loops load more values up front, and the gate weights are staged in LDS. Every grid.sync after phase A is replaced by a custom two-level barrier, per XCD and then global, built on atomics with a spin timeout. These changes target pipeline stalls, barrier cost and task overhead, but they raise LDS use and the new barrier adds correctness risk.

```diff
diff --git a/kernel.hip b/kernel.hip
--- a/kernel.hip
+++ b/kernel.hip
@@ -13,7 +13,7 @@
 using f32x4 = __attribute__((ext_vector_type(4))) float;
 
 #define NTHREADS 512
-#define LDS_BYTES 131072
+#define LDS_BYTES 155648
 constexpr int kNP = 16384;
 constexpr int kT = 17408;
 constexpr int kINW = 5640;
@@ -32,6 +32,7 @@
   float* X1;
   bf16_t* HFF;
   unsigned* counter;
+  unsigned* bar;
 };
 
 constexpr size_t O_YP = 0;
@@ -96,42 +97,79 @@
   for (int i = 0; i < 4; i++) {
     int b = tid + i * 512;
     int row = b >> 3;
-    int ch = (b & 7) ^ (row & 7);
+    int ch = (b & 7) ^ ((row >> 1) & 7);
     glds16(A + (size_t)row * lda + k0 + ch * 8, st + b * 16);
   }
 #pragma unroll
   for (int i = 0; i < 2; i++) {
     int b = tid + i * 512;
     int row = b >> 3;
-    int ch = (b & 7) ^ (row & 7);
+    int ch = (b & 7) ^ ((row >> 1) & 7);
     glds16(B + (size_t)row * ldb + k0 + ch * 8, st + 32768 + b * 16);
   }
 }
-__device__ __forceinline__ void gemm_mainloop(const bf16_t* __restrict__ A, int lda, const bf16_t* __restrict__ B,
-                                              int ldb, int K, char* smem, f32x4 (&acc)[4][4]) {
+__device__ __forceinline__ void gemm_prologue(const bf16_t* __restrict__ A, int lda, const bf16_t* __restrict__ B, int ldb,
+                                              char* smem, int& cur) {
+  __syncthreads();
+  cur = 0;
+  gemm_stage(A, lda, B, ldb, 0, smem);
+  gemm_stage(A, lda, B, ldb, 64, smem + 49152);
+}
+template <bool BATCH = true>
+__device__ __forceinline__ void gemm_tile(const bf16_t* __restrict__ A, int lda, const bf16_t* __restrict__ B, int ldb,
+                                          int K, const bf16_t* __restrict__ nA, int nlda, const bf16_t* __restrict__ nB,
+                                          int nldb, bool has_next, char* smem, f32x4 (&acc)[4][4], int& cur) {
   const int tid = launder_tid(), lane = tid & 63, w = tid >> 6, wr = w >> 1, wc = w & 1;
   const int fr = lane & 15, fq = lane >> 4;
   const int nt = K >> 6;
-  __syncthreads();
-  gemm_stage(A, lda, B, ldb, 0, smem);
   for (int t = 0; t < nt; t++) {
-    asm volatile("s_waitcnt vmcnt(0)" ::: "memory");
-    __syncthreads();
-    if (t + 1 < nt) gemm_stage(A, lda, B, ldb, (t + 1) << 6, smem + ((t + 1) & 1) * 49152);
-    const char* sa = smem + (t & 1) * 49152;
+    if (t == 0) asm volatile("s_waitcnt vmcnt(0)" ::: "memory");
+    else if (t + 1 < nt || has_next) asm volatile("s_waitcnt vmcnt(6)" ::: "memory");
+    else asm volatile("s_waitcnt vmcnt(0)" ::: "memory");
+    __builtin_amdgcn_s_barrier();
+    asm volatile("" ::: "memory");
+    {
+      int nxt = cur + 2;
+      if (nxt >= 3) nxt -= 3;
+      if (t + 2 < nt) gemm_stage(A, lda, B, ldb, (t + 2) << 6, smem + nxt * 49152);
+      else if (has_next) gemm_stage(nA, nlda, nB, nldb, (t + 2 - nt) << 6, smem + nxt * 49152);
+    }
+    const char* sa = smem + cur * 49152;
+    cur = (cur == 2) ? 0 : cur + 1;
     const char* sb = sa + 32768;
-#pragma unroll
-    for (int ks = 0; ks < 2; ks++) {
-      bf16x8 af[4], bfr[4];
-      const int ch = ((ks * 4 + fq) ^ (fr & 7)) * 16;
-#pragma unroll
-      for (int m = 0; m < 4; m++) af[m] = lds8(sa + (wr * 64 + m * 16 + fr) * 128 + ch);
-#pragma unroll
-      for (int n = 0; n < 4; n++) bfr[n] = lds8(sb + (wc * 64 + n * 16 + fr) * 128 + ch);
-#pragma unroll
-      for (int m = 0; m < 4; m++)
-#pragma unroll
-        for (int n = 0; n < 4; n++) acc[m][n] = MFMA(af[m], bfr[n], acc[m][n]);
+    if (BATCH) {
+      bf16x8 af[2][4], bfr[2][4];
+#pragma unroll
+      for (int ks = 0; ks < 2; ks++) {
+        const int ch = ((ks * 4 + fq) ^ ((fr >> 1) & 7)) * 16;
+#pragma unroll
+        for (int m = 0; m < 4; m++) af[ks][m] = lds8(sa + (wr * 64 + m * 16 + fr) * 128 + ch);
+#pragma unroll
+        for (int n = 0; n < 4; n++) bfr[ks][n] = lds8(sb + (wc * 64 + n * 16 + fr) * 128 + ch);
+      }
+      __builtin_amdgcn_s_setprio(1);
+#pragma unroll
+      for (int ks = 0; ks < 2; ks++) {
+#pragma unroll
+        for (int m = 0; m < 4; m++)
+#pragma unroll
+          for (int n = 0; n < 4; n++) acc[m][n] = MFMA(af[ks][m], bfr[ks][n], acc[m][n]);
+      }
+      __builtin_amdgcn_s_setprio(0);
+    } else {
+#pragma unroll
+      for (int ks = 0; ks < 2; ks++) {
+        bf16x8 af[4], bfr[4];
+        const int ch = ((ks * 4 + fq) ^ ((fr >> 1) & 7)) * 16;
+#pragma unroll
+        for (int m = 0; m < 4; m++) af[m] = lds8(sa + (wr * 64 + m * 16 + fr) * 128 + ch);
+#pragma unroll
+        for (int n = 0; n < 4; n++) bfr[n] = lds8(sb + (wc * 64 + n * 16 + fr) * 128 + ch);
+#pragma unroll
+        for (int m = 0; m < 4; m++)
+#pragma unroll
+          for (int n = 0; n < 4; n++) acc[m][n] = MFMA(af[m], bfr[n], acc[m][n]);
+      }
     }
   }
 }
@@ -149,44 +187,55 @@
     for (int n = 0; n < 4; n++) acc[m][n] = (f32x4){0.f, 0.f, 0.f, 0.f};
 }
 
-__device__ void transpose_tile(const float* __restrict__ src, int lds_, bf16_t* __restrict__ dst, int ldd, int k0,
-                               int nbase, int mode, char* smem) {
+__device__ __forceinline__ void transpose_quad(const float* __restrict__ src, int lds_, size_t sstep, bf16_t* __restrict__ dst, int ldd,
+                               int k0, int kstep, int nbase, int nstep, int mode, char* smem) {
   float* tl = (float*)smem;
   const int tid = launder_tid();
+  float4 v[4][2];
+#pragma unroll
+  for (int q = 0; q < 4; q++)
+#pragma unroll
+    for (int i = 0; i < 2; i++) {
+      int idx = tid + i * 512;
+      int k = idx >> 4, n4 = (idx & 15) * 4;
+      v[q][i] = *(const float4*)(src + q * sstep + (size_t)k * lds_ + n4);
+    }
   __syncthreads();
 #pragma unroll
-  for (int i = 0; i < 2; i++) {
-    int idx = tid + i * 512;
-    int k = idx >> 4, n4 = (idx & 15) * 4;
-    float4 v = *(const float4*)(src + (size_t)k * lds_ + n4);
-    tl[k * 65 + n4 + 0] = v.x;
-    tl[k * 65 + n4 + 1] = v.y;
-    tl[k * 65 + n4 + 2] = v.z;
-    tl[k * 65 + n4 + 3] = v.w;
-  }
+  for (int q = 0; q < 4; q++)
+#pragma unroll
+    for (int i = 0; i < 2; i++) {
+      int idx = tid + i * 512;
+      int k = idx >> 4, n4 = (idx & 15) * 4;
+      float* t = tl + q * 4160 + k * 65 + n4;
+      t[0] = v[q][i].x;
+      t[1] = v[q][i].y;
+      t[2] = v[q][i].z;
+      t[3] = v[q][i].w;
+    }
   __syncthreads();
-  int n = tid >> 3, kc = (tid & 7) * 8;
-  float v[8];
-#pragma unroll
-  for (int e = 0; e < 8; e++) v[e] = tl[(kc + e) * 65 + n];
-  int nrow = (mode == 0) ? (nbase + n) : (nbase + (n >> 5) * 64 + (n & 31));
-  uint4 o;
-  o.x = pack2(v[0], v[1]);
-  o.y = pack2(v[2], v[3]);
-  o.z = pack2(v[4], v[5]);
-  o.w = pack2(v[6], v[7]);
-  *(uint4*)(dst + (size_t)nrow * ldd + k0 + kc) = o;
+  const int n = tid >> 3, kc = (tid & 7) * 8;
+#pragma unroll
+  for (int q = 0; q < 4; q++) {
+    float o[8];
+#pragma unroll
+    for (int e = 0; e < 8; e++) o[e] = tl[q * 4160 + (kc + e) * 65 + n];
+    const int nb = nbase + q * nstep;
+    const int nrow = (mode == 0) ? (nb + n) : (nb + (n >> 5) * 64 + (n & 31));
+    uint4 pk = {pack2(o[0], o[1]), pack2(o[2], o[3]), pack2(o[4], o[5]), pack2(o[6], o[7])};
+    *(uint4*)(dst + (size_t)nrow * ldd + k0 + q * kstep + kc) = pk;
+  }
 }
 
 constexpr int A_MOD = 96;
-constexpr int A_WT = 4032;
-constexpr int A_VC = 2048;
+constexpr int A_WT = 1008;
+constexpr int A_VC = 512;
 constexpr int A_KC = 256;
 constexpr int A_PAD = 128;
 constexpr int A_MISC = 1;
 constexpr int A_TOTAL = A_MOD + A_WT + A_VC + A_KC + A_PAD + A_MISC;
 
-__device__ void phase_a(const Params& p, char* smem) {
+__device__ __forceinline__ void phase_a(const Params& p, char* smem) {
   const int tid = launder_tid();
   for (int task = blockIdx.x; task < A_TOTAL; task += gridDim.x) {
     int id = task;
@@ -205,11 +254,15 @@
 #pragma unroll
       for (int s = 0; s < 24; s++) acc[s] = 0.f;
       const float* wp = p.w_ada + (size_t)(ks * 128) * 6144 + col;
-#pragma unroll 8
-      for (int kk = 0; kk < 128; kk++) {
-        float wv = wp[(size_t)kk * 6144];
-#pragma unroll
-        for (int s = 0; s < 24; s++) acc[s] += sc[s * 128 + kk] * wv;
+#pragma unroll 1
+      for (int kb = 0; kb < 128; kb += 32) {
+        float wv[32];
+#pragma unroll
+        for (int j = 0; j < 32; j++) wv[j] = wp[(size_t)(kb + j) * 6144];
+#pragma unroll
+        for (int j = 0; j < 32; j++)
+#pragma unroll
+          for (int s = 0; s < 24; s++) acc[s] += sc[s * 128 + kb + j] * wv[j];
       }
 #pragma unroll
       for (int s = 0; s < 24; s++) p.modp[(size_t)(ks * 24 + s) * 6144 + col] = acc[s];
@@ -217,38 +270,38 @@
     }
     id -= A_MOD;
     if (id < A_WT) {
-      if (id < 1408) {
-        int kt = id / 88, nt = id % 88;
-        int scol = nt < 56 ? nt * 64 : 3592 + (nt - 56) * 64;
-        int drow = nt < 56 ? nt * 64 : 3584 + (nt - 56) * 64;
-        transpose_tile(p.w_in + (size_t)kt * 64 * kINW + scol, kINW, p.Wt_in, 1024, kt * 64, drow, 0, smem);
-      } else if (id < 1536) {
-        int i2 = id - 1408, kt = i2 / 16, nt = i2 % 16;
-        transpose_tile(p.w_a + (size_t)kt * 64 * 1024 + nt * 64, 1024, p.Wt_a, 512, kt * 64, nt * 64, 0, smem);
-      } else if (id < 1664) {
-        int i2 = id - 1536, kt = i2 / 16, nt = i2 % 16;
-        transpose_tile(p.w_b + (size_t)kt * 64 * 1024 + nt * 64, 1024, p.Wt_b, 512, kt * 64, nt * 64, 0, smem);
-      } else if (id < 1920) {
-        int i2 = id - 1664, kt = i2 / 16, nt = i2 % 16;
-        transpose_tile(p.w_out + (size_t)kt * 64 * 1024 + nt * 64, 1024, p.Wt_out, 1024, kt * 64, nt * 64, 0, smem);
-      } else if (id < 2624) {
-        int i2 = id - 1920, kt = i2 / 44, nt = i2 % 44;
-        transpose_tile(p.w_gate + (size_t)kt * 64 * 2816 + nt * 64, 2816, p.Wt_gu, 1024, kt * 64, nt * 128, 1, smem);
-      } else if (id < 3328) {
-        int i2 = id - 2624, kt = i2 / 44, nt = i2 % 44;
-        transpose_tile(p.w_up + (size_t)kt * 64 * 2816 + nt * 64, 2816, p.Wt_gu, 1024, kt * 64, nt * 128 + 32, 1, smem);
+      if (id < 352) {
+        int kt = id / 22, nq = id % 22;
+        int scol = nq < 14 ? nq * 256 : 3592 + (nq - 14) * 256;
+        int drow = nq < 14 ? nq * 256 : 3584 + (nq - 14) * 256;
+        transpose_quad(p.w_in + (size_t)kt * 64 * kINW + scol, kINW, 64, p.Wt_in, 1024, kt * 64, 0, drow, 64, 0, smem);
+      } else if (id < 384) {
+        int i2 = id - 352, kt = i2 / 4, nq = i2 % 4;
+        transpose_quad(p.w_a + (size_t)kt * 64 * 1024 + nq * 256, 1024, 64, p.Wt_a, 512, kt * 64, 0, nq * 256, 64, 0, smem);
+      } else if (id < 416) {
+        int i2 = id - 384, kt = i2 / 4, nq = i2 % 4;
+        transpose_quad(p.w_b + (size_t)kt * 64 * 1024 + nq * 256, 1024, 64, p.Wt_b, 512, kt * 64, 0, nq * 256, 64, 0, smem);
+      } else if (id < 480) {
+        int i2 = id - 416, kt = i2 / 4, nq = i2 % 4;
+        transpose_quad(p.w_out + (size_t)kt * 64 * 1024 + nq * 256, 1024, 64, p.Wt_out, 1024, kt * 64, 0, nq * 256, 64, 0, smem);
+      } else if (id < 656) {
+        int i2 = id - 480, kt = i2 / 11, nq = i2 % 11;
+        transpose_quad(p.w_gate + (size_t)kt * 64 * 2816 + nq * 256, 2816, 64, p.Wt_gu, 1024, kt * 64, 0, nq * 512, 128, 1, smem);
+      } else if (id < 832) {
+        int i2 = id - 656, kt = i2 / 11, nq = i2 % 11;
+        transpose_quad(p.w_up + (size_t)kt * 64 * 2816 + nq * 256, 2816, 64, p.Wt_gu, 1024, kt * 64, 0, nq * 512 + 32, 128, 1, smem);
       } else {
-        int i2 = id - 3328, kt = i2 / 16, nt = i2 % 16;
-        transpose_tile(p.w_down + (size_t)kt * 64 * 1024 + nt * 64, 1024, p.Wt_down, 2816, kt * 64, nt * 64, 0, smem);
+        int i2 = id - 832, kt = i2 / 4, nq = i2 % 4;
+        transpose_quad(p.w_down + (size_t)kt * 64 * 1024 + nq * 256, 1024, 64, p.Wt_down, 2816, kt * 64, 0, nq * 256, 64, 0, smem);
       }
       continue;
     }
     id -= A_WT;
     if (id < A_VC) {
-      int bh = id >> 4, jt = id & 15;
+      int bh = id >> 2, jq = id & 3;
       int b = bh >> 3, h = bh & 7;
-      transpose_tile(p.cache_v + ((size_t)(b * 1024 + jt * 64) * 8 + h) * 64, 512, p.VTs + (size_t)bh * 64 * 1152, 1152,
-                     jt * 64, 0, 0, smem);
+      transpose_quad(p.cache_v + ((size_t)(b * 1024 + jq * 256) * 8 + h) * 64, 512, (size_t)64 * 512,
+                     p.VTs + (size_t)bh * 64 * 1152, 1152, jq * 256, 64, 0, 0, 0, smem);
       continue;
     }
     id -= A_VC;
@@ -287,9 +340,10 @@
   }
 }
 
-__device__ void norm_task(const Params& p, int task, int which, char* smem) {
+__device__ __forceinline__ void norm_task(const Params& p, int task, int which, char* smem) {
   float* sm_scale = (float*)smem;
   float* sm_shift = sm_scale + 1024;
+  const float* sm_wg = sm_shift + 1024;
   const int tid = launder_tid(), lane = tid & 63, w = tid >> 6;
   const int row0 = task * 32;
   const int seq = seq_of(row0);
@@ -314,29 +368,34 @@
     sm_shift[c] = sh;
   }
   __syncthreads();
+  float4 v[4][4];
+#pragma unroll
   for (int i = 0; i < 4; i++) {
-    int row = row0 + w * 4 + i;
+    const int row = row0 + w * 4 + i;
     const float* xr = which ? (p.X1 + (size_t)row * 1024) : xrow(p, row);
-    float4 v[4];
+#pragma unroll
+    for (int j = 0; j < 4; j++) v[i][j] = *(const float4*)(xr + j * 256 + lane * 4);
+  }
+#pragma unroll
+  for (int i = 0; i < 4; i++) {
+    const int row = row0 + w * 4 + i;
     float ss = 0.f;
 #pragma unroll
-    for (int j = 0; j < 4; j++) {
-      v[j] = *(const float4*)(xr + j * 256 + lane * 4);
-      ss += v[j].x * v[j].x + v[j].y * v[j].y + v[j].z * v[j].z + v[j].w * v[j].w;
-    }
+    for (int j = 0; j < 4; j++)
+      ss += v[i][j].x * v[i][j].x + v[i][j].y * v[i][j].y + v[i][j].z * v[i][j].z + v[i][j].w * v[i][j].w;
     ss = wave_sum(ss);
     float rstd = rsqrtf(ss * (1.0f / 1024.0f) + 1e-6f);
 #pragma unroll
     for (int j = 0; j < 4; j++) {
       int c = j * 256 + lane * 4;
       float4 sc = *(const float4*)(sm_scale + c), sh = *(const float4*)(sm_shift + c);
-      v[j].x = v[j].x * rstd * sc.x + sh.x;
-      v[j].y = v[j].y * rstd * sc.y + sh.y;
-      v[j].z = v[j].z * rstd * sc.z + sh.z;
-      v[j].w = v[j].w * rstd * sc.w + sh.w;
+      v[i][j].x = v[i][j].x * rstd * sc.x + sh.x;
+      v[i][j].y = v[i][j].y * rstd * sc.y + sh.y;
+      v[i][j].z = v[i][j].z * rstd * sc.z + sh.z;
+      v[i][j].w = v[i][j].w * rstd * sc.w + sh.w;
       uint2 o;
-      o.x = pack2(v[j].x, v[j].y);
-      o.y = pack2(v[j].z, v[j].w);
+      o.x = pack2(v[i][j].x, v[i][j].y);
+      o.y = pack2(v[i][j].z, v[i][j].w);
       *(uint2*)(p.U + (size_t)row * 1024 + c) = o;
     }
     if (which == 0) {
@@ -346,8 +405,8 @@
         float a = 0.f;
 #pragma unroll
         for (int j = 0; j < 4; j++) {
-          float4 wv = *(const float4*)(p.wg + gi * 1024 + j * 256 + lane * 4);
-          a += v[j].x * wv.x + v[j].y * wv.y + v[j].z * wv.z + v[j].w * wv.w;
+          float4 wv = *(const float4*)(sm_wg + gi * 1024 + j * 256 + lane * 4);
+          a += v[i][j].x * wv.x + v[i][j].y * wv.y + v[i][j].z * wv.z + v[i][j].w * wv.w;
         }
         gv[gi] = wave_sum(a);
       }
@@ -361,8 +420,12 @@
     }
   }
 }
-__device__ void phase_b(const Params& p, char* smem) {
+__device__ __forceinline__ void phase_b(const Params& p, char* smem) {
   const int NTASK = kT / 32;
+  {
+    float* swg = (float*)smem + 2048;
+    for (int i = threadIdx.x; i < 8192; i += 512) swg[i] = p.w_in[(size_t)(i & 1023) * kINW + 3584 + (i >> 10)];
+  }
   for (int task = blockIdx.x; task < NTASK + 288; task += gridDim.x) {
     if (task < NTASK) {
       norm_task(p, task, 0, smem);
@@ -376,26 +439,33 @@
     }
   }
 }
-__device__ void phase_g(const Params& p, char* smem) {
+__device__ __forceinline__ void phase_g(const Params& p, char* smem) {
   for (int task = blockIdx.x; task < kT / 32; task += gridDim.x) norm_task(p, task, 1, smem);
 }
 
-__device__ void gate_task(const Params& p, int seq, int h, char* smem);
-__device__ void phase_c(const Params& p, char* smem) {
+__device__ __forceinline__ void gate_task(const Params& p, int seq, int h, char* smem);
+__device__ __forceinline__ void phase_c(const Params& p, char* smem) {
   const int MT = 68, NT = 44;
   const int tid = launder_tid(), lane = tid & 63, w = tid >> 6, wr = w >> 1, wc = w & 1, fr = lane & 15, fq = lane >> 4;
-  for (int item = blockIdx.x; item < 96 + MT * NT; item += gridDim.x) {
-    if (item < 96) {
-      if (item < 32) gate_task(p, item >> 2, item & 3, smem);
-      else gate_task(p, 8 + ((item - 32) >> 2), item & 3, smem);
-      continue;
-    }
-    const int tile = item - 96;
-    int mt, nt;
+  for (int item = blockIdx.x; item < 96; item += gridDim.x) {
+    if (item < 32) gate_task(p, item >> 2, item & 3, smem);
+    else gate_task(p, 8 + ((item - 32) >> 2), item & 3, smem);
+  }
+  int cur = 0;
+  {
+    int mt0, nt0;
+    tile_map(blockIdx.x, MT, NT, mt0, nt0);
+    gemm_prologue(p.U + (size_t)mt0 * 256 * 1024, 1024, p.Wt_in + (size_t)nt0 * 128 * 1024, 1024, smem, cur);
+  }
+  for (int tile = blockIdx.x; tile < MT * NT; tile += gridDim.x) {
+    int mt, nt, nmt, nnt;
     tile_map(tile, MT, NT, mt, nt);
+    const bool hn = tile + (int)gridDim.x < MT * NT;
+    tile_map(hn ? tile + (int)gridDim.x : tile, MT, NT, nmt, nnt);
     f32x4 acc[4][4];
     zero_acc(acc);
-    gemm_mainloop(p.U + (size_t)mt * 256 * 1024, 1024, p.Wt_in + (size_t)nt * 128 * 1024, 1024, 1024, smem, acc);
+    gemm_tile(p.U + (size_t)mt * 256 * 1024, 1024, p.Wt_in + (size_t)nt * 128 * 1024, 1024, 1024,
+              p.U + (size_t)nmt * 256 * 1024, 1024, p.Wt_in + (size_t)nnt * 128 * 1024, 1024, hn, smem, acc, cur);
     const int rbase = mt * 256 + wr * 64;
     const int seq = seq_of(rbase);
     const bool isp = seq < 8;
@@ -475,7 +545,7 @@
 }
 
 __device__ __forceinline__ void lds_barrier() { asm volatile("s_waitcnt lgkmcnt(0)\n\ts_barrier" ::: "memory"); }
-__device__ void attn_task(const Params& p, int seq, int h, int qt, char* smem) {
+__device__ __forceinline__ void attn_task(const Params& p, int seq, int h, int qt, char* smem) {
   const int tid = launder_tid(), lane = tid & 63, w = tid >> 6, fr = lane & 15, fq = lane >> 4;
   const bool isp = seq < 8;
   const int sb = seq - 8;
@@ -615,7 +685,7 @@
 }
 
 
-__device__ void gate_task(const Params& p, int seq, int h, char* smem) {
+__device__ __forceinline__ void gate_task(const Params& p, int seq, int h, char* smem) {
   const int tid = launder_tid(), lane = tid & 63, w = tid >> 6;
   const bool isp = seq < 8;
   const int sb = seq - 8;
@@ -686,7 +756,7 @@
   }
 }
 
-__device__ void mlpre_task(const Params& p, int seq, int h, int c, char* smem) {
+__device__ __forceinline__ void mlpre_task(const Params& p, int seq, int h, int c, char* smem) {
   const bool isp = seq < 8;
   const int sb = seq - 8;
   const int grow0 = isp ? seq * 2048 : kNP + sb * 64;
@@ -833,7 +903,7 @@
   }
 }
 
-__device__ void mlstm_task(const Params& p, int seq, int h, char* smem) {
+__device__ __forceinline__ void mlstm_task(const Params& p, int seq, int h, char* smem) {
   const bool isp = seq < 8;
   const int sb = seq - 8;
   const int L = isp ? 2048 : 64;
@@ -1101,13 +1171,13 @@
 constexpr int D_ML_S = 64;
 constexpr int D_TOTAL = D_ML_P + D_AT_P + D_AT_S + D_ML_S;
 
-__device__ void phase_d0(const Params& p, char* smem) {
+__device__ __forceinline__ void phase_d0(const Params& p, char* smem) {
   for (int item = blockIdx.x; item < 1088; item += gridDim.x) {
     if (item < 1024) mlpre_task(p, item >> 7, (item >> 5) & 3, item & 31, smem);
     else mlpre_task(p, 8 + ((item - 1024) >> 2), item & 3, 0, smem);
   }
 }
-__device__ void phase_d(const Params& p, char* smem, int cidx) {
+__device__ __forceinline__ void phase_d(const Params& p, char* smem, int cidx) {
   int* sTask = (int*)(smem + LDS_BYTES - 16);
   for (;;) {
     __syncthreads();
@@ -1133,16 +1203,25 @@
   }
 }
 
-__device__ void phase_e(const Params& p, char* smem) {
+__device__ __forceinline__ void phase_e(const Params& p, char* smem) {
   const int MT = 68, NT = 8;
   const int tid = launder_tid(), lane = tid & 63, w = tid >> 6, wr = w >> 1, wc = w & 1, fr = lane & 15, fq = lane >> 4;
+  int cur = 0;
+  {
+    int mt0, nt0;
+    tile_map(blockIdx.x, MT, NT, mt0, nt0);
+    gemm_prologue(p.YA + (size_t)mt0 * 256 * 512, 512, p.Wt_a + (size_t)nt0 * 128 * 512, 512, smem, cur);
+  }
   for (int tile = blockIdx.x; tile < MT * NT; tile += gridDim.x) {
     int mt, nt;
     tile_map(tile, MT, NT, mt, nt);
     f32x4 acc[4][4];
-    uint2 res[4][4];
     zero_acc(acc);
-    gemm_mainloop(p.YA + (size_t)mt * 256 * 512, 512, p.Wt_a + (size_t)nt * 128 * 512, 512, 512, smem, acc);
+    const bool hn = tile + (int)gridDim.x < MT * NT;
+    int nmt, nnt;
+    tile_map(hn ? tile + (int)gridDim.x : tile, MT, NT, nmt, nnt);
+    gemm_tile(p.YA + (size_t)mt * 256 * 512, 512, p.Wt_a + (size_t)nt * 128 * 512, 512, 512,
+              p.YB + (size_t)mt * 256 * 512, 512, p.Wt_b + (size_t)nt * 128 * 512, 512, true, smem, acc, cur);
 #pragma unroll
     for (int m = 0; m < 4; m++)
 #pragma unroll
@@ -1150,11 +1229,15 @@
         const int col = nt * 128 + wc * 64 + n * 16 + fr;
         const int row4 = mt * 256 + wr * 64 + m * 16 + fq * 4;
         const bf16_t* gp = p.GA + (size_t)row4 * 1024 + col;
-        res[m][n].x = pack2(acc[m][n][0] * bf2f(gp[0]), acc[m][n][1] * bf2f(gp[1024]));
-        res[m][n].y = pack2(acc[m][n][2] * bf2f(gp[2048]), acc[m][n][3] * bf2f(gp[3072]));
+        bf16_t* mp = p.MER + (size_t)row4 * 1024 + col;
+        mp[0] = f2bf(acc[m][n][0] * bf2f(gp[0]));
+        mp[1024] = f2bf(acc[m][n][1] * bf2f(gp[1024]));
+        mp[2048] = f2bf(acc[m][n][2] * bf2f(gp[2048]));
+        mp[3072] = f2bf(acc[m][n][3] * bf2f(gp[3072]));
       }
     zero_acc(acc);
-    gemm_mainloop(p.YB + (size_t)mt * 256 * 512, 512, p.Wt_b + (size_t)nt * 128 * 512, 512, 512, smem, acc);
+    gemm_tile(p.YB + (size_t)mt * 256 * 512, 512, p.Wt_b + (size_t)nt * 128 * 512, 512, 512,
+              p.YA + (size_t)nmt * 256 * 512, 512, p.Wt_a + (size_t)nnt * 128 * 512, 512, hn, smem, acc, cur);
 #pragma unroll
     for (int m = 0; m < 4; m++)
 #pragma unroll
@@ -1163,22 +1246,31 @@
         const int row4 = mt * 256 + wr * 64 + m * 16 + fq * 4;
         const bf16_t* gp = p.GB + (size_t)row4 * 1024 + col;
         bf16_t* mp = p.MER + (size_t)row4 * 1024 + col;
-        mp[0] = f2bf(__uint_as_float(res[m][n].x << 16) + acc[m][n][0] * bf2f(gp[0]));
-        mp[1024] = f2bf(__uint_as_float(res[m][n].x & 0xffff0000u) + acc[m][n][1] * bf2f(gp[1024]));
-        mp[2048] = f2bf(__uint_as_float(res[m][n].y << 16) + acc[m][n][2] * bf2f(gp[2048]));
-        mp[3072] = f2bf(__uint_as_float(res[m][n].y & 0xffff0000u) + acc[m][n][3] * bf2f(gp[3072]));
-      }
-  }
-}
-__device__ void phase_f(const Params& p, char* smem) {
+        mp[0] = f2bf(bf2f(mp[0]) + acc[m][n][0] * bf2f(gp[0]));
+        mp[1024] = f2bf(bf2f(mp[1024]) + acc[m][n][1] * bf2f(gp[1024]));
+        mp[2048] = f2bf(bf2f(mp[2048]) + acc[m][n][2] * bf2f(gp[2048]));
+        mp[3072] = f2bf(bf2f(mp[3072]) + acc[m][n][3] * bf2f(gp[3072]));
+      }
+  }
+}
+__device__ __forceinline__ void phase_f(const Params& p, char* smem) {
   const int MT = 68, NT = 8;
   const int tid = launder_tid(), lane = tid & 63, w = tid >> 6, wr = w >> 1, wc = w & 1, fr = lane & 15, fq = lane >> 4;
+  int cur = 0;
+  {
+    int mt0, nt0;
+    tile_map(blockIdx.x, MT, NT, mt0, nt0);
+    gemm_prologue(p.MER + (size_t)mt0 * 256 * 1024, 1024, p.Wt_out + (size_t)nt0 * 128 * 1024, 1024, smem, cur);
+  }
   for (int tile = blockIdx.x; tile < MT * NT; tile += gridDim.x) {
-    int mt, nt;
+    int mt, nt, nmt, nnt;
     tile_map(tile, MT, NT, mt, nt);
+    const bool hn = tile + (int)gridDim.x < MT * NT;
+    tile_map(hn ? tile + (int)gridDim.x : tile, MT, NT, nmt, nnt);
     f32x4 acc[4][4];
     zero_acc(acc);
-    gemm_mainloop(p.MER + (size_t)mt * 256 * 1024, 1024, p.Wt_out + (size_t)nt * 128 * 1024, 1024, 1024, smem, acc);
+    gemm_tile(p.MER + (size_t)mt * 256 * 1024, 1024, p.Wt_out + (size_t)nt * 128 * 1024, 1024, 1024,
+              p.MER + (size_t)nmt * 256 * 1024, 1024, p.Wt_out + (size_t)nnt * 128 * 1024, 1024, hn, smem, acc, cur);
     const int seq = seq_of(mt * 256 + wr * 64);
 #pragma unroll
     for (int n = 0; n < 4; n++) {
@@ -1196,15 +1288,24 @@
     }
   }
 }
-__device__ void phase_h(const Params& p, char* smem) {
+__device__ __forceinline__ void phase_h(const Params& p, char* smem) {
   const int MT = 68, NT = 44;
   const int tid = launder_tid(), lane = tid & 63, w = tid >> 6, wr = w >> 1, wc = w & 1, fr = lane & 15, fq = lane >> 4;
+  int cur = 0;
+  {
+    int mt0, nt0;
+    tile_map(blockIdx.x, MT, NT, mt0, nt0);
+    gemm_prologue(p.U + (size_t)mt0 * 256 * 1024, 1024, p.Wt_gu + (size_t)nt0 * 128 * 1024, 1024, smem, cur);
+  }
   for (int tile = blockIdx.x; tile < MT * NT; tile += gridDim.x) {
-    int mt, nt;
+    int mt, nt, nmt, nnt;
     tile_map(tile, MT, NT, mt, nt);
+    const bool hn = tile + (int)gridDim.x < MT * NT;
+    tile_map(hn ? tile + (int)gridDim.x : tile, MT, NT, nmt, nnt);
     f32x4 acc[4][4];
     zero_acc(acc);
-    gemm_mainloop(p.U + (size_t)mt * 256 * 1024, 1024, p.Wt_gu + (size_t)nt * 128 * 1024, 1024, 1024, smem, acc);
+    gemm_tile(p.U + (size_t)mt * 256 * 1024, 1024, p.Wt_gu + (size_t)nt * 128 * 1024, 1024, 1024,
+              p.U + (size_t)nmt * 256 * 1024, 1024, p.Wt_gu + (size_t)nnt * 128 * 1024, 1024, hn, smem, acc, cur);
 #pragma unroll
     for (int m = 0; m < 4; m++)
 #pragma unroll
@@ -1217,15 +1318,24 @@
       }
   }
 }
-__device__ void phase_i(const Params& p, char* smem) {
+__device__ __forceinline__ void phase_i(const Params& p, char* smem) {
   const int MT = 68, NT = 8;
   const int tid = launder_tid(), lane = tid & 63, w = tid >> 6, wr = w >> 1, wc = w & 1, fr = lane & 15, fq = lane >> 4;
+  int cur = 0;
+  {
+    int mt0, nt0;
+    tile_map(blockIdx.x, MT, NT, mt0, nt0);
+    gemm_prologue(p.HFF + (size_t)mt0 * 256 * 2816, 2816, p.Wt_down + (size_t)nt0 * 128 * 2816, 2816, smem, cur);
+  }
   for (int tile = blockIdx.x; tile < MT * NT; tile += gridDim.x) {
-    int mt, nt;
+    int mt, nt, nmt, nnt;
     tile_map(tile, MT, NT, mt, nt);
+    const bool hn = tile + (int)gridDim.x < MT * NT;
+    tile_map(hn ? tile + (int)gridDim.x : tile, MT, NT, nmt, nnt);
     f32x4 acc[4][4];
     zero_acc(acc);
-    gemm_mainloop(p.HFF + (size_t)mt * 256 * 2816, 2816, p.Wt_down + (size_t)nt * 128 * 2816, 2816, 2816, smem, acc);
+    gemm_tile(p.HFF + (size_t)mt * 256 * 2816, 2816, p.Wt_down + (size_t)nt * 128 * 2816, 2816, 2816,
+              p.HFF + (size_t)nmt * 256 * 2816, 2816, p.Wt_down + (size_t)nnt * 128 * 2816, 2816, hn, smem, acc, cur);
     const int seq = seq_of(mt * 256 + wr * 64);
 #pragma unroll
     for (int n = 0; n < 4; n++) {
@@ -1243,52 +1353,110 @@
     }
   }
 }
-__device__ void phase_j(const Params& p) {
+__device__ __forceinline__ void phase_j(const Params& p) {
   const int tid = launder_tid(), lane = tid & 63, w = tid >> 6;
-  for (int rb = blockIdx.x; rb < kT / 8; rb += gridDim.x) {
-    int row = rb * 8 + w;
-    const float* xr = p.X1 + (size_t)row * 1024;
-    float4 v[4];
-    float ss = 0.f;
-#pragma unroll
-    for (int j = 0; j < 4; j++) {
-      v[j] = *(const float4*)(xr + j * 256 + lane * 4);
-      ss += v[j].x * v[j].x + v[j].y * v[j].y + v[j].z * v[j].z + v[j].w * v[j].w;
-    }
-    ss = wave_sum(ss);
-    float rstd = rsqrtf(ss * (1.0f / 1024.0f) + 1e-6f);
-    float* o = p.out + (row < kNP ? O_YP + (size_t)row * 1024 : O_YS + (size_t)(row - kNP) * 1024);
-#pragma unroll
-    for (int j = 0; j < 4; j++) {
-      int c = j * 256 + lane * 4;
-      float4 g = *(const float4*)(p.final_g + c);
-      float4 r4;
-      r4.x = v[j].x * rstd * g.x;
-      r4.y = v[j].y * rstd * g.y;
-      r4.z = v[j].z * rstd * g.z;
-      r4.w = v[j].w * rstd * g.w;
-      *(float4*)(o + c) = r4;
-    }
-  }
-}
+  for (int g = blockIdx.x * 8 + w; g < kT / 4; g += gridDim.x * 8) {
+    float4 v[4][4];
+#pragma unroll
+    for (int i = 0; i < 4; i++)
+#pragma unroll
+      for (int j = 0; j < 4; j++) v[i][j] = *(const float4*)(p.X1 + (size_t)(g * 4 + i) * 1024 + j * 256 + lane * 4);
+#pragma unroll
+    for (int i = 0; i < 4; i++) {
+      const int row = g * 4 + i;
+      float ss = 0.f;
+#pragma unroll
+      for (int j = 0; j < 4; j++)
+        ss += v[i][j].x * v[i][j].x + v[i][j].y * v[i][j].y + v[i][j].z * v[i][j].z + v[i][j].w * v[i][j].w;
+      ss = wave_sum(ss);
+      float rstd = rsqrtf(ss * (1.0f / 1024.0f) + 1e-6f);
+      float* o = p.out + (row < kNP ? O_YP + (size_t)row * 1024 : O_YS + (size_t)(row - kNP) * 1024);
+#pragma unroll
+      for (int j = 0; j < 4; j++) {
+        int c = j * 256 + lane * 4;
+        float4 gg = *(const float4*)(p.final_g + c);
+        float4 r4;
+        r4.x = v[i][j].x * rstd * gg.x;
+        r4.y = v[i][j].y * rstd * gg.y;
+        r4.z = v[i][j].z * rstd * gg.z;
+        r4.w = v[i][j].w * rstd * gg.w;
+        *(float4*)(o + c) = r4;
+      }
+    }
+  }
+}
+
+#define XB_TMO      128
+#define XB_XCNT(j)  (256  + 64 * (j))
+#define XB_XSUB(j)  (1280 + 64 * (j))
+#define XB_XGEN(j)  (2304 + 64 * (j))
+#define XB_TOP      3328
+#define XB_TOPGEN   3392
+#define XCD_BAR_WORDS 3456
+#define XB_SPIN_CAP (1u << 18)
+#define LAS __attribute__((address_space(3)))
+
+__device__ __forceinline__ unsigned xb_ld(unsigned* p)              { return __hip_atomic_load(p, __ATOMIC_RELAXED, __HIP_MEMORY_SCOPE_AGENT); }
+__device__ __forceinline__ unsigned xb_add(unsigned* p, unsigned v) { return __hip_atomic_fetch_add(p, v, __ATOMIC_RELAXED, __HIP_MEMORY_SCOPE_AGENT); }
+__device__ __forceinline__ unsigned xb_xcc_id() { return (unsigned)__builtin_amdgcn_s_getreg((3 << 11) | 20) & 0xFu; }
+#define XB_SPIN(cond, bar) do { unsigned _sp = 0; while (cond) { __builtin_amdgcn_s_sleep(1); \
+    if ((++_sp & 255u) == 0u) { if (xb_ld(&(bar)[XB_TMO])) break; if (_sp > XB_SPIN_CAP) { atomicAdd(&(bar)[XB_TMO], 1u); break; } } } } while (0)
+
+struct XcdBarrier {
+    unsigned* bar; unsigned x;
+    volatile LAS unsigned* st;
+};
+
+__device__ __forceinline__ XcdBarrier xcd_barrier_post(unsigned* bar, volatile LAS unsigned* st) {
+    XcdBarrier b; b.bar = bar; b.x = xb_xcc_id(); b.st = st;
+    if (threadIdx.x == 0) (void)xb_add(&bar[XB_XCNT(b.x)], 1u);
+    return b;
+}
+__device__ __forceinline__ void xcd_barrier_complete(unsigned* bar, unsigned x, unsigned& nloc, unsigned& nx) {
+    const unsigned G = gridDim.x * gridDim.y * gridDim.z;
+    unsigned sum, cnt, mine, sp = 0u;
+    for (;;) {
+        sum = 0u; cnt = 0u; mine = 0u;
+#pragma unroll
+        for (unsigned j = 0; j < 16; ++j) { const unsigned c = xb_ld(&bar[XB_XCNT(j)]); sum += c; cnt += (c > 0u) ? 1u : 0u; mine = (j == x) ? c : mine; }
+        if (sum == G) break;
+        __builtin_amdgcn_s_sleep(1);
+        if ((++sp & 255u) == 0u) { if (xb_ld(&bar[XB_TMO])) break; if (sp > XB_SPIN_CAP) { atomicAdd(&bar[XB_TMO], 1u); break; } }
+    }
+    nloc = mine > 0u ? mine : 1u; nx = cnt > 0u ? cnt : 1u;
+}
+
+__device__ __forceinline__ void xcd_barrier(const XcdBarrier& b) {
+    asm volatile("s_waitcnt vmcnt(0)" ::: "memory");
+    __syncthreads();
+    if (threadIdx.x == 0) {
+        unsigned* bar = b.bar;
+        __builtin_amdgcn_s_waitcnt(0);
+        unsigned nloc = b.st[0], nx = b.st[1];
+        if (nloc == 0u) { xcd_barrier_complete(bar, b.x, nloc, nx); b.st[0] = nloc; b.st[1] = nx; }
+        const unsigned old = xb_add(&bar[XB_XSUB(b.x)], 1u);
+        const unsigned gen = old / nloc;
+        if (old + 1u == (gen + 1u) * nloc) {
+            __builtin_amdgcn_fence(__ATOMIC_RELEASE, "agent");
+            asm volatile("s_waitcnt vmcnt(0)" ::: "memory");
+            const unsigned og = xb_add(&bar[XB_TOP], 1u);
+            const unsigned tg = og / nx;
+            if (og + 1u == (tg + 1u) * nx) xb_add(&bar[XB_TOPGEN], 1u);
+            else XB_SPIN(xb_ld(&bar[XB_TOPGEN]) == tg, bar);
+            __builtin_amdgcn_fence(__ATOMIC_ACQUIRE, "agent");
+            xb_add(&bar[XB_XGEN(b.x)], 1u);
+            asm volatile("s_waitcnt vmcnt(0)" ::: "memory");
+        } else {
+            XB_SPIN(xb_ld(&bar[XB_XGEN(b.x)]) == gen, bar);
+            __builtin_amdgcn_fence(__ATOMIC_ACQUIRE, "agent");
+            asm volatile("s_waitcnt vmcnt(0)" ::: "memory");
+        }
+    }
+    __syncthreads();
+}
+
 
 extern __shared__ __attribute__((aligned(16))) char dyn_smem[];
-
-__device__ __forceinline__ void run_phase(const Params& p, int ph, char* smem) {
-  switch (ph) {
-    case 0: phase_a(p, smem); break;
-    case 1: phase_b(p, smem); break;
-    case 2: phase_c(p, smem); break;
-    case 3: phase_d(p, smem, 0); break;
-    case 10: phase_d0(p, smem); break;
-    case 4: phase_e(p, smem); break;
-    case 5: phase_f(p, smem); break;
-    case 6: phase_g(p, smem); break;
-    case 7: phase_h(p, smem); break;
-    case 8: phase_i(p, smem); break;
-    default: phase_j(p); break;
-  }
-}
 
 #ifndef REP_A
 #define REP_A 1
@@ -1307,45 +1475,47 @@
 #endif
 __global__ void __launch_bounds__(NTHREADS) mega_kernel(Params p) {
   cg::grid_group grid = cg::this_grid();
+  volatile LAS unsigned* xst = (volatile LAS unsigned*)(dyn_smem + LDS_BYTES - 32);
+  if (threadIdx.x < 4) xst[threadIdx.x] = 0u;
+  __syncthreads();
+  XcdBarrier xb = xcd_barrier_post(p.bar, xst);
 #pragma unroll 1
   for (int r = 0; r < REP_A; r++) {
     phase_a(p, dyn_smem);
     grid.sync();
   }
   phase_b(p, dyn_smem);
-  grid.sync();
+  xcd_barrier(xb);
 #pragma unroll 1
   for (int r = 0; r < REP_C; r++) {
     phase_c(p, dyn_smem);
-    grid.sync();
+    xcd_barrier(xb);
   }
   phase_d0(p, dyn_smem);
-  grid.sync();
+  xcd_barrier(xb);
 #pragma unroll 1
   for (int r = 0; r < REP_D; r++) {
     phase_d(p, dyn_smem, r);
-    grid.sync();
+    xcd_barrier(xb);
   }
 #pragma unroll 1
   for (int r = 0; r < REP_E; r++) {
     phase_e(p, dyn_smem);
-    grid.sync();
+    xcd_barrier(xb);
   }
   phase_f(p, dyn_smem);
-  grid.sync();
+  xcd_barrier(xb);
   phase_g(p, dyn_smem);
-  grid.sync();
+  xcd_barrier(xb);
 #pragma unroll 1
   for (int r = 0; r < REP_H; r++) {
     phase_h(p, dyn_smem);
-    grid.sync();
+    xcd_barrier(xb);
   }
   phase_i(p, dyn_smem);
-  grid.sync();
+  xcd_barrier(xb);
   phase_j(p);
 }
-__global__ void __launch_bounds__(NTHREADS) phase_kernel(Params p, int ph) { run_phase(p, ph, dyn_smem); }
-
 extern "C" void kernel_launch(void* const* d_in, const int* in_sizes, int n_in, void* d_out, int out_size, void* d_ws,
                               size_t ws_size, hipStream_t stream) {
   Params p{};
@@ -1393,6 +1563,7 @@
   p.X1 = (float*)alloc((size_t)kT * 1024 * 4);
   p.HFF = (bf16_t*)alloc((size_t)kT * 2816 * 2);
   p.counter = (unsigned*)alloc(256);
+  p.bar = (unsigned*)alloc(XCD_BAR_WORDS * 4);
 
 #if ONE_LAUNCH
   static int grid_blocks = 0;
@@ -1405,15 +1576,9 @@
     if (per_cu < 1) per_cu = 1;
     grid_blocks = cus * per_cu;
   }
+  (void)hipMemsetAsync(p.bar, 0, XCD_BAR_WORDS * 4, stream);
   void* args[] = {&p};
   hipError_t e = hipLaunchCooperativeKernel((void*)mega_kernel, dim3(grid_blocks), dim3(NTHREADS), args, LDS_BYTES, stream);
   if (e != hipSuccess) fprintf(stderr, "cooperative launch failed: %s (grid %d)\n", hipGetErrorString(e), grid_blocks);
-#else
-  static int init = 0;
-  if (!init) {
-    hipFuncSetAttribute((const void*)phase_kernel, hipFuncAttributeMaxDynamicSharedMemorySize, LDS_BYTES);
-    init = 1;
-  }
-  for (int ph = 0; ph < 10; ph++) phase_kernel<<<256, NTHREADS, LDS_BYTES, stream>>>(p, ph);
 #endif
 }
```

Result: faster. 1.464 ms (-14.6%).
